# Kernel tuning notes

Hardware: AMD Instinct MI355X
Metric: run time of the kernel (lower is better)

The kernel has to match this reference:

```python
import jax
import jax.numpy as jnp
from jax import lax
import numpy as np

D_MODEL = 1024
BATCH = 8
SEQ = 4096
DEPTH = 2

HEAD_DIM = 64
ROT_DIM = HEAD_DIM // 4
ROPE_THETA = 500000.0
NORM_EPS = 1e-6
NEG_INF = -1e30
ATTN_SCALE = HEAD_DIM ** -0.5
Q_CHUNK = 32

N_BRANCH = 3
BRANCH_HEADS = 8
BRANCH_WIDTH = BRANCH_HEADS * HEAD_DIM

DIL_PATTERNS = ((128, 1), (512, 4), (2048, 16))
N_GROUPS_A = len(DIL_PATTERNS)

IDX_HEADS = 8
IDX_DIM = 64
IDX_ROT = IDX_DIM // 4
IDX_TOPK_MAX = 256

MOBA_BLOCK = 256
MOBA_TOPK = 3

A_QKV_COLS = 3 * N_GROUPS_A * BRANCH_WIDTH
B_QKV_COLS = 3 * BRANCH_WIDTH
IDX_Q_COLS = IDX_HEADS * IDX_DIM
IDX_K_COLS = IDX_DIM
IDX_W_COLS = IDX_HEADS
C_QKV_COLS = 3 * BRANCH_WIDTH
SILU_GATE_COLS = N_BRANCH * BRANCH_WIDTH
MERGE_GATE_COLS = N_BRANCH * D_MODEL
IN_COLS = (A_QKV_COLS, B_QKV_COLS, IDX_Q_COLS, IDX_K_COLS, IDX_W_COLS,
           C_QKV_COLS, SILU_GATE_COLS, MERGE_GATE_COLS)
N_IN = sum(IN_COLS)
SPLIT_POINTS = tuple(int(c) for c in np.cumsum(IN_COLS)[:-1])


def rms_norm(x, g):
    xf = x.astype(jnp.float32)
    y = xf * lax.rsqrt(jnp.mean(xf * xf, axis=-1, keepdims=True) + NORM_EPS)
    return (y * g.astype(jnp.float32)).astype(x.dtype)


def rope_tables(positions, rot_dim):
    inv = ROPE_THETA ** (-jnp.arange(0, rot_dim, 2, dtype=jnp.float32) / rot_dim)
    ang = positions.astype(jnp.float32)[..., None] * inv
    return jnp.cos(ang)[:, :, None, :], jnp.sin(ang)[:, :, None, :]


def partial_rope(x, cos, sin):
    half = cos.shape[-1]
    xf = x.astype(jnp.float32)
    x1, x2, rest = xf[..., :half], xf[..., half:2 * half], xf[..., 2 * half:]
    out = jnp.concatenate([x1 * cos - x2 * sin, x2 * cos + x1 * sin, rest], axis=-1)
    return out.astype(x.dtype)


def banded_attention(q, k, v, band):
    N, n, dh = q.shape
    nb = -(-n // band)
    pad = nb * band - n
    qb = jnp.pad(q, ((0, 0), (0, pad), (0, 0))).reshape(N, nb, band, dh)
    kp = jnp.pad(k, ((0, 0), (band, pad), (0, 0)))
    vp = jnp.pad(v, ((0, 0), (band, pad), (0, 0)))

    def windows(t):
        return jnp.concatenate([t[:, :-band].reshape(N, nb, band, dh),
                                t[:, band:].reshape(N, nb, band, dh)], axis=2)

    kw, vw = windows(kp), windows(vp)
    s = jnp.einsum('nbqd,nbkd->nbqk', qb, kw, preferred_element_type=jnp.float32) * ATTN_SCALE
    i = jnp.arange(band)[:, None]
    j = jnp.arange(2 * band)[None, :]
    dist = i + band - j
    blk = jnp.arange(nb)[:, None, None]
    valid = (dist >= 0) & (dist <= band) & ((blk > 0) | (j >= band))
    s = jnp.where(valid, s, NEG_INF)
    m = jnp.max(s, axis=-1, keepdims=True)
    p = jnp.exp(s - m)
    den = jnp.sum(p, axis=-1, keepdims=True)
    o = jnp.einsum('nbqk,nbkd->nbqd', (p / den).astype(v.dtype), vw)
    lse = (m + jnp.log(den))[..., 0]
    return o.reshape(N, nb * band, dh)[:, :n], lse.reshape(N, nb * band)[:, :n]


def dilated_attention(q, k, v):
    B, S, _, dh = q.shape
    H = BRANCH_HEADS
    q = q.reshape(B, S, N_GROUPS_A, H, dh)
    k = k.reshape(B, S, N_GROUPS_A, H, dh)
    v = v.reshape(B, S, N_GROUPS_A, H, dh)
    outs, lses = [], []
    for g, (window, dil) in enumerate(DIL_PATTERNS):
        n = S // dil

        def fold(t):
            return t[:, :, g].reshape(B, n, dil, H, dh).transpose(0, 2, 3, 1, 4).reshape(B * dil * H, n, dh)

        o, lse = banded_attention(fold(q), fold(k), fold(v), window // dil)
        outs.append(o.reshape(B, dil, H, n, dh).transpose(0, 3, 1, 2, 4).reshape(B, S, H, dh))
        lses.append(lse.reshape(B, dil, H, n).transpose(0, 3, 1, 2).reshape(B, S, H))
    o = jnp.stack(outs, axis=2)
    wts = jax.nn.softmax(jnp.stack(lses, axis=2), axis=2)
    return jnp.einsum('bsgh,bsghd->bshd', wts.astype(o.dtype), o)


def dsa_attention(q, k, v, q_idx, k_idx, w_idx):
    B, S, H, dh = q.shape
    topk = min(IDX_TOPK_MAX, S // 4)
    b_i = jnp.arange(B)[:, None, None]
    s_pos = jnp.arange(S)
    k_idx32 = k_idx.astype(jnp.float32)

    def chunk(c):
        t0 = c * Q_CHUNK
        qc = lax.dynamic_slice_in_dim(q, t0, Q_CHUNK, axis=1)
        qi = lax.dynamic_slice_in_dim(q_idx, t0, Q_CHUNK, axis=1).astype(jnp.float32)
        wi = lax.dynamic_slice_in_dim(w_idx, t0, Q_CHUNK, axis=1).astype(jnp.float32)
        t = t0 + jnp.arange(Q_CHUNK)
        logits = jnp.einsum('bqhd,bsd->bqhs', qi, k_idx32) * (IDX_DIM ** -0.5)
        score = jnp.einsum('bqh,bqhs->bqs', wi * (IDX_HEADS ** -0.5), jax.nn.relu(logits))
        score = jnp.where(s_pos[None, None, :] <= t[None, :, None], score, NEG_INF)
        _, idx = lax.top_k(score, topk)
        ok = idx <= t[None, :, None]
        ks = k[b_i, idx]
        vs = v[b_i, idx]
        s = jnp.einsum('bqhd,bqkhd->bqhk', qc, ks, preferred_element_type=jnp.float32) * ATTN_SCALE
        s = jnp.where(ok[:, :, None, :], s, NEG_INF)
        p = jax.nn.softmax(s, axis=-1)
        return jnp.einsum('bqhk,bqkhd->bqhd', p.astype(v.dtype), vs)

    out = lax.map(chunk, jnp.arange(S // Q_CHUNK))
    return out.transpose(1, 0, 2, 3, 4).reshape(B, S, H, dh)


def moba_attention(q, k, v):
    B, S, H, dh = q.shape
    nblk = -(-S // MOBA_BLOCK)
    pad = nblk * MOBA_BLOCK - S
    kp = jnp.pad(k, ((0, 0), (0, pad), (0, 0), (0, 0)))
    vp = jnp.pad(v, ((0, 0), (0, pad), (0, 0), (0, 0)))
    kb = kp.reshape(B, nblk, MOBA_BLOCK, H, dh).transpose(0, 3, 1, 2, 4)
    vb = vp.reshape(B, nblk, MOBA_BLOCK, H, dh).transpose(0, 3, 1, 2, 4)
    kmean = jnp.mean(kb.astype(jnp.float32), axis=3)
    topb = min(MOBA_TOPK, nblk - 1)
    b_i = jnp.arange(B)[:, None, None, None]
    h_i = jnp.arange(H)[None, :, None, None]
    blk_ids = jnp.arange(nblk)
    in_blk = jnp.arange(MOBA_BLOCK)

    def chunk(c):
        t0 = c * Q_CHUNK
        qc = lax.dynamic_slice_in_dim(q, t0, Q_CHUNK, axis=1).transpose(0, 2, 1, 3)
        t = t0 + jnp.arange(Q_CHUNK)
        own = t0 // MOBA_BLOCK
        k_own = lax.dynamic_index_in_dim(kb, own, axis=2, keepdims=False)
        v_own = lax.dynamic_index_in_dim(vb, own, axis=2, keepdims=False)
        s_own = jnp.einsum('bhqd,bhkd->bhqk', qc, k_own, preferred_element_type=jnp.float32) * ATTN_SCALE
        causal = (own * MOBA_BLOCK + in_blk)[None, :] <= t[:, None]
        s_own = jnp.where(causal, s_own, NEG_INF)
        if topb > 0:
            gate = jnp.einsum('bhqd,bhnd->bhqn', qc.astype(jnp.float32), kmean)
            gate = jnp.where(blk_ids < own, gate, NEG_INF)
            _, bidx = lax.top_k(gate, topb)
            okb = bidx < own
            ks = kb[b_i, h_i, bidx]
            vs = vb[b_i, h_i, bidx]
            s_sel = jnp.einsum('bhqd,bhqnkd->bhqnk', qc, ks, preferred_element_type=jnp.float32) * ATTN_SCALE
            s_sel = jnp.where(okb[..., None], s_sel, NEG_INF).reshape(B, H, Q_CHUNK, topb * MOBA_BLOCK)
            p = jax.nn.softmax(jnp.concatenate([s_sel, s_own], axis=-1), axis=-1).astype(v.dtype)
            p_sel = p[..., :topb * MOBA_BLOCK].reshape(B, H, Q_CHUNK, topb, MOBA_BLOCK)
            p_own = p[..., topb * MOBA_BLOCK:]
            o = (jnp.einsum('bhqnk,bhqnkd->bhqd', p_sel, vs)
                 + jnp.einsum('bhqk,bhkd->bhqd', p_own, v_own))
        else:
            p_own = jax.nn.softmax(s_own, axis=-1).astype(v.dtype)
            o = jnp.einsum('bhqk,bhkd->bhqd', p_own, v_own)
        return o.transpose(0, 2, 1, 3)

    out = lax.map(chunk, jnp.arange(S // Q_CHUNK))
    return out.transpose(1, 0, 2, 3, 4).reshape(B, S, H, dh)


def hybrid_layer(x, cos, sin, cos_i, sin_i, norm_g, w_in, qk_g, w_br, w_out):
    B, S, _ = x.shape
    h = rms_norm(x, norm_g)
    proj = jnp.einsum('bsd,dc->bsc', h, w_in)
    a_qkv, b_qkv, q_idx, k_idx, w_idx, c_qkv, z, g = jnp.split(proj, SPLIT_POINTS, axis=-1)

    def heads(t, n_heads):
        t = t.reshape(B, S, 3, n_heads, HEAD_DIM)
        return t[:, :, 0], t[:, :, 1], t[:, :, 2]

    def prep_qk(q, k, mixer):
        q = partial_rope(rms_norm(q, qk_g[mixer, 0]), cos, sin)
        k = partial_rope(rms_norm(k, qk_g[mixer, 1]), cos, sin)
        return q, k

    qa, ka, va = heads(a_qkv, N_GROUPS_A * BRANCH_HEADS)
    qa, ka = prep_qk(qa, ka, 0)
    o_a = dilated_attention(qa, ka, va)

    qb, kb, vb = heads(b_qkv, BRANCH_HEADS)
    qb, kb = prep_qk(qb, kb, 1)
    q_idx = partial_rope(q_idx.reshape(B, S, IDX_HEADS, IDX_DIM), cos_i, sin_i)
    k_idx = partial_rope(k_idx[:, :, None, :], cos_i, sin_i)[:, :, 0]
    o_b = dsa_attention(qb, kb, vb, q_idx, k_idx, w_idx)

    qc, kc, vc = heads(c_qkv, BRANCH_HEADS)
    qc, kc = prep_qk(qc, kc, 2)
    o_c = moba_attention(qc, kc, vc)

    o = jnp.stack([o_a, o_b, o_c], axis=2).reshape(B, S, N_BRANCH, BRANCH_WIDTH)
    o = o * jax.nn.silu(z.reshape(B, S, N_BRANCH, BRANCH_WIDTH))
    y = jnp.einsum('bsnc,ncd->bsnd', o, w_br)
    gate = jax.nn.sigmoid(g.reshape(B, S, N_BRANCH, D_MODEL))
    merged = jnp.sum(gate * y, axis=2)
    return x + jnp.einsum('bsd,de->bse', merged, w_out)


def setup_inputs(seed: int = 0) -> dict:
    key = jax.random.key(seed)
    ks = jax.random.split(key, 7)
    x = jax.random.normal(ks[0], (BATCH, SEQ, D_MODEL), jnp.float32)
    offsets = jax.random.randint(ks[1], (BATCH, 1), 0, 2048, dtype=jnp.int32)
    positions = (offsets + jnp.arange(SEQ, dtype=jnp.int32)[None, :]).astype(jnp.int32)
    norm_g = 1.0 + 0.1 * jax.random.normal(ks[2], (DEPTH, D_MODEL), jnp.float32)
    w_in = jax.random.normal(ks[3], (DEPTH, D_MODEL, N_IN), jnp.float32) * (D_MODEL ** -0.5)
    qk_g = 1.0 + 0.1 * jax.random.normal(ks[4], (DEPTH, N_BRANCH, 2, HEAD_DIM), jnp.float32)
    w_br = jax.random.normal(ks[5], (DEPTH, N_BRANCH, BRANCH_WIDTH, D_MODEL), jnp.float32) * (BRANCH_WIDTH ** -0.5)
    w_out = jax.random.normal(ks[6], (DEPTH, D_MODEL, D_MODEL), jnp.float32) * (D_MODEL ** -0.5)
    return {'x': x, 'positions': positions, 'norm_g': norm_g, 'w_in': w_in,
            'qk_g': qk_g, 'w_br': w_br, 'w_out': w_out}


def reference(x, positions, norm_g, w_in, qk_g, w_br, w_out):
    cos, sin = rope_tables(positions, ROT_DIM)
    cos_i, sin_i = rope_tables(positions, IDX_ROT)
    for layer in range(DEPTH):
        x = hybrid_layer(x, cos, sin, cos_i, sin_i, norm_g[layer], w_in[layer],
                         qk_g[layer], w_br[layer], w_out[layer])
    return x
```

## Files before the change

kernel.hip:

```cpp
#include <hip/hip_runtime.h>
#include <hip/hip_cooperative_groups.h>
#include <cstdio>
#include <cstdint>
namespace cg = cooperative_groups;
#define ATTN_LDS 0

typedef unsigned short bf16_t;
typedef short bf16x8 __attribute__((ext_vector_type(8)));
typedef short s16x4 __attribute__((ext_vector_type(4)));
typedef float f32x4 __attribute__((ext_vector_type(4)));
typedef float f32x16 __attribute__((ext_vector_type(16)));
typedef unsigned u32x4 __attribute__((ext_vector_type(4)));
typedef unsigned u32x2 __attribute__((ext_vector_type(2)));
#define DI __device__ __forceinline__

constexpr int S = 4096, DM = 1024, NB = 8, DEPTH = 2;
constexpr int NIN = 12872, NPAD = 13056;
constexpr int BG = 4, TG = BG * S, NGRP = NB / BG;
constexpr int NTHREADS = 512;
constexpr int SHM_BYTES = 131072;
constexpr float QSCALE = 0.125f * 1.4426950408889634f;
constexpr float LN2F = 0.6931471805599453f;
constexpr int SEL_CAP = 768;

constexpr size_t al256(size_t x) { return (x + 255) & ~(size_t)255; }
constexpr size_t OFF_WTIN = 0;
constexpr size_t OFF_WTBR = OFF_WTIN + al256((size_t)NPAD * DM * 2);
constexpr size_t OFF_WTOUT = OFF_WTBR + al256((size_t)DEPTH * 3 * DM * 512 * 2);
constexpr size_t OFF_CS = OFF_WTOUT + al256((size_t)DEPTH * DM * DM * 2);
constexpr size_t OFF_XB = OFF_CS + al256((size_t)NB * S * 8 * 8);
constexpr size_t OFF_OA = OFF_XB;
constexpr size_t OFF_SS = OFF_XB + al256((size_t)3 * TG * 512 * 2);
constexpr size_t OFF_QA = OFF_SS + al256((size_t)TG * 8 * 4);
constexpr size_t OFF_KA = OFF_QA + al256((size_t)TG * 1536 * 2);
constexpr size_t OFF_VA = OFF_KA + al256((size_t)TG * 1536 * 2);
constexpr size_t OFF_MF = OFF_QA;
constexpr size_t OFF_MB = OFF_VA;
constexpr size_t OFF_QB = OFF_VA + al256((size_t)TG * 1536 * 2);
constexpr size_t OFF_KB = OFF_QB + al256((size_t)TG * 512 * 2);
constexpr size_t OFF_VB = OFF_KB + al256((size_t)TG * 512 * 2);
constexpr size_t OFF_QC = OFF_VB + al256((size_t)TG * 512 * 2);
constexpr size_t OFF_KC = OFF_QC + al256((size_t)TG * 512 * 2);
constexpr size_t OFF_VC = OFF_KC + al256((size_t)TG * 512 * 2);
constexpr size_t OFF_IQ = OFF_VC + al256((size_t)TG * 512 * 2);
constexpr size_t OFF_IK = OFF_IQ + al256((size_t)TG * 512 * 2);
constexpr size_t OFF_IW = OFF_IK + al256((size_t)TG * 64 * 2);
constexpr size_t OFF_SZ = OFF_IW + al256((size_t)TG * 8 * 4);
constexpr size_t OFF_SG = OFF_SZ + al256((size_t)TG * 1536 * 2);
constexpr size_t OFF_LSE = OFF_SG + al256((size_t)TG * 3072 * 2);
constexpr size_t OFF_MASK = OFF_LSE + al256((size_t)3 * TG * 8 * 4);
constexpr size_t OFF_KM = OFF_MASK + al256((size_t)BG * S * (S / 8));
static_assert((size_t)TG * DM * 4 <= (size_t)2 * TG * 1536 * 2 && (size_t)TG * DM * 2 <= (size_t)TG * 1536 * 2, "overlay sizes");
constexpr size_t OFF_BAR = OFF_KM + al256((size_t)BG * 8 * 16 * 64 * 2 * 2);
constexpr size_t WS_NEED = OFF_BAR + 256;

struct Params {
    const float* x; const int* pos; const float* norm_g; const float* w_in; const float* qk_g; const float* w_br; const float* w_out;
    float* out; char* ws; int dupmask; int pad_;
};

DI int ltid() { int t = threadIdx.x; asm volatile("" : "+v"(t)); return t; }
DI unsigned cvt_pk_bf16(float lo, float hi) { unsigned r; asm volatile("v_cvt_pk_bf16_f32 %0, %1, %2" : "=v"(r) : "v"(lo), "v"(hi)); return r; }
DI bf16_t f2bf(float x) { return (bf16_t)(cvt_pk_bf16(x, 0.f) & 0xffffu); }
DI float bf2f(bf16_t v) { return __uint_as_float(((unsigned)v) << 16); }
DI float fexp2(float x) { return __builtin_amdgcn_exp2f(x); }
DI float shx(float v, int mask) { const int l = ltid() & 63; return __int_as_float(__builtin_amdgcn_ds_bpermute((l ^ mask) << 2, __float_as_int(v))); }
DI float wave_sum(float v) { for (int o = 32; o > 0; o >>= 1) v += shx(v, o); return v; }
DI int f2sort(float f) { int i = __float_as_int(f); return i ^ ((i >> 31) & 0x7fffffff); }
DI float sort2f(int i) { return __int_as_float(i ^ ((i >> 31) & 0x7fffffff)); }
#define MFMA32(a, b, c) __builtin_amdgcn_mfma_f32_32x32x16_bf16((a), (b), (c), 0, 0, 0)
#define MFMA16(a, b, c) __builtin_amdgcn_mfma_f32_16x16x32_bf16((a), (b), (c), 0, 0, 0)

DI void grid_barrier(unsigned* cnt, unsigned& target, unsigned G) {
    __syncthreads();
    target += G;
    if (threadIdx.x == 0) {
        __threadfence();
        __hip_atomic_fetch_add(cnt, 1u, __ATOMIC_RELAXED, __HIP_MEMORY_SCOPE_AGENT);
        while (__hip_atomic_load(cnt, __ATOMIC_RELAXED, __HIP_MEMORY_SCOPE_AGENT) < target) __builtin_amdgcn_s_sleep(2);
        __threadfence();
    }
    __syncthreads();
}

DI int src_col_of_group(int hg) { return hg <= 104 ? hg * 64 : (hg <= 200 ? 6728 + (hg - 105) * 64 : 6720); }

DI void convert_tile(const float* src, int ld_src, int k0, int n_src0, int n_valid, const float* kscale, bf16_t* dst, int ld_dst, int n_dst0, float* tl  ) {
    const int tid = ltid();
    __syncthreads();
#pragma unroll
    for (int i = 0; i < 8; ++i) {
        int e = tid + i * 512, kk = e >> 6, nn = e & 63;
        float v = 0.f;
        if (nn < n_valid) { v = src[(size_t)(k0 + kk) * ld_src + n_src0 + nn]; if (kscale) v *= kscale[k0 + kk]; }
        tl[kk * 65 + nn] = v;
    }
    __syncthreads();
#pragma unroll
    for (int i = 0; i < 4; ++i) {
        int e = tid + i * 512, nn = e >> 5, kp = (e & 31) * 2;
        unsigned w = cvt_pk_bf16(tl[kp * 65 + nn], tl[(kp + 1) * 65 + nn]);
        *(unsigned*)(dst + (size_t)(n_dst0 + nn) * ld_dst + k0 + kp) = w;
    }
}

DI void xprep_tokens(const float* xsrc  , bf16_t* xb, float* ss, int tok_begin, int tok_end) {
    const int lane = ltid() & 63, wid = ltid() >> 6;
    for (int t = tok_begin + wid; t < tok_end; t += 8) {
        const float* xr = xsrc + (size_t)t * DM;
        float sum = 0.f;
#pragma unroll
        for (int i = 0; i < 4; ++i) {
            f32x4 v = *(const f32x4*)(xr + i * 256 + lane * 4);
            sum += v[0] * v[0] + v[1] * v[1] + v[2] * v[2] + v[3] * v[3];
            u32x2 w; w[0] = cvt_pk_bf16(v[0], v[1]); w[1] = cvt_pk_bf16(v[2], v[3]);
            *(u32x2*)(xb + (size_t)t * DM + i * 256 + lane * 4) = w;
        }
        sum = wave_sum(sum);
        if (lane < 8) ss[(size_t)t * 8 + lane] = lane == 0 ? sum : 0.f;
    }
}

DI void convert_win_tile(const Params& p, int l, int it, float* tl) {
    const int hg = it / 16, kt = it % 16;
    const int nvalid = hg <= 200 ? 64 : (hg == 201 ? 8 : 0);
    convert_tile(p.w_in + (size_t)l * DM * NIN, NIN, kt * 64, src_col_of_group(hg), nvalid, p.norm_g + l * DM, (bf16_t*)(p.ws + OFF_WTIN), DM, hg * 64, tl);
}
DI void phase_prep(const Params& p, char* shm) {
    char* ws = p.ws;
    const int G = gridDim.x, bid = blockIdx.x, tid = ltid();
    float2* cs = (float2*)(ws + OFF_CS);
    for (int e = bid * NTHREADS + tid; e < NB * S * 8; e += G * NTHREADS) {
        int i = e & 7, t = e >> 3;
        float inv = powf(500000.0f, -(float)(2 * i) / 16.0f);
        float ang = (float)p.pos[t] * inv;
        double rev = (double)ang * 0.15915494309189535;
        rev -= floor(rev);
        float rf = (float)rev;
        cs[e] = make_float2(__builtin_amdgcn_cosf(rf), __builtin_amdgcn_sinf(rf));
    }
    float* tl = (float*)shm;
    const int n_in_tiles = 16 * 204, n_br_tiles = DEPTH * 3 * 8 * 16, n_out_tiles = DEPTH * 16 * 16;
    for (int it = bid; it < n_in_tiles + n_br_tiles + n_out_tiles; it += G) {
        if (it < n_in_tiles) {
            convert_win_tile(p, 0, it, tl);
        } else if (it < n_in_tiles + n_br_tiles) {
            int r = it - n_in_tiles; int ln = r / 128, q = r % 128, kt = q / 16, nt = q % 16;
            convert_tile(p.w_br + (size_t)ln * 512 * DM, DM, kt * 64, nt * 64, 64, nullptr, (bf16_t*)(ws + OFF_WTBR) + (size_t)ln * DM * 512, 512, nt * 64, tl);
        } else {
            int r = it - n_in_tiles - n_br_tiles; int l = r / 256, q = r % 256, kt = q / 16, nt = q % 16;
            convert_tile(p.w_out + (size_t)l * DM * DM, DM, kt * 64, nt * 64, 64, nullptr, (bf16_t*)(ws + OFF_WTOUT) + (size_t)l * DM * DM, DM, nt * 64, tl);
        }
    }
    int per = (TG + G - 1) / G;
    int tb = bid * per, te = tb + per < TG ? tb + per : TG;
    xprep_tokens(p.x, (bf16_t*)(ws + OFF_XB), (float*)(ws + OFF_SS), tb, te);
}

constexpr int BM = 256, BK = 64, HALF = 128, NXCD = 8, WGM = 8, HT = HALF * BK;
DI int lds_byte(int r, int c) { int st = (r >> 4) * 2 + (c >> 5), rr = r & 15, cc = c & 31, ob = rr * 64 + cc * 2; return st * 1024 + (ob ^ (((ob >> 9) & 1) << 5)); }
DI void stage_rc(int b, int& R, int& C) { int st = b / 1024, sb = b % 1024, swz = sb ^ (((sb >> 9) & 1) << 5); R = (st >> 1) * 16 + swz / 64; C = (st & 1) * 32 + (swz % 64) / 2; }

#define SA(b, h) (shm + ((b) * 2 + (h)) * HT)
#define SB(b, h) (shm + (4 + (b) * 2 + (h)) * HT)
DI void glds16(const void* sbase, unsigned voff, unsigned lds_dst) {
    unsigned keep;
    asm volatile("s_mov_b32 %0, m0\n\ts_mov_b32 m0, %3\n\ts_nop 0\n\tglobal_load_lds_dwordx4 %1, %2\n\ts_mov_b32 m0, %0"
                 : "=&s"(keep) : "v"(voff), "s"(sbase), "s"(lds_dst) : "memory");
}
#define STAGE(P, BASE, LD, br, kt, VOFF) do { const bf16_t* _gp = (BASE) + (size_t)(br) * (LD) + (size_t)(kt) * BK; \
    const unsigned _l0 = (unsigned)(size_t)(P) + wbase16; \
    glds16(_gp, VOFF[0], _l0); glds16(_gp, VOFF[1], _l0 + 8192u); } while (0)
#define LDA(dst, b, h) _Pragma("unroll") for (int m = 0; m < 4; ++m) _Pragma("unroll") for (int k = 0; k < 2; ++k) \
    dst[m][k] = *reinterpret_cast<const bf16x8*>((char*)SA(b, h) + lds_byte(wr * 64 + m * 16 + fr, k * 32 + fq * 8))
#define LDB(dst, b, h) _Pragma("unroll") for (int n = 0; n < 2; ++n) _Pragma("unroll") for (int k = 0; k < 2; ++k) \
    dst[n][k] = *reinterpret_cast<const bf16x8*>((char*)SB(b, h) + lds_byte(wc * 32 + n * 16 + fr, k * 32 + fq * 8))
#define MMA(ai, bj, At, Bt_) do { __builtin_amdgcn_s_setprio(1); \
    _Pragma("unroll") for (int m = 0; m < 4; ++m) _Pragma("unroll") for (int n = 0; n < 2; ++n) _Pragma("unroll") for (int k = 0; k < 2; ++k) \
      acc[ai][bj][m][n] = MFMA16(At[m][k], Bt_[n][k], acc[ai][bj][m][n]); \
    __builtin_amdgcn_s_setprio(0); } while (0)
#define WAIT_V(n) asm volatile("s_waitcnt vmcnt(" #n ")" ::: "memory")
#define WAIT_L(n) asm volatile("s_waitcnt lgkmcnt(" #n ")" ::: "memory")
#define BAR __builtin_amdgcn_s_barrier()
#define SCHED __builtin_amdgcn_sched_barrier(0)

DI int fold_tok(int rho, int sh) { const int b = rho >> 12, rb = rho & (S - 1); return (b << 12) + (((rb & ((S >> sh) - 1)) << sh) + (rb >> (12 - sh))); }
template <bool FOLD, class Epi>
DI void gemm_phase(const bf16_t* __restrict__ Abase, int lda, size_t a_sub, int M, const bf16_t* __restrict__ Bbase, int ldb, size_t b_sub, int N, int K, int nsub,
                   Epi& epi, __attribute__((address_space(3))) bf16_t* shm) {
    const int nM = M / BM, nN = N / BM, nwg = nM * nN;
    const int wid = ltid() >> 6, lane = ltid() & 63, wr = wid >> 2, wc = wid & 3, fr = lane & 15, fq = lane >> 4;
    const int nt = K / BK;
    unsigned voffA[2], voffB0[2], voffB1[2];
    const unsigned wbase16 = __builtin_amdgcn_readfirstlane((ltid() & ~63u) * 16u);
#pragma unroll
    for (int i = 0; i < 2; ++i) { int r_, c_; stage_rc(ltid() * 16 + i * 8192, r_, c_); voffA[i] = (unsigned)(r_ * lda + c_) * 2u; }
    for (int L = blockIdx.x; L < nwg; L += gridDim.x) {
        int wgid = L;
        { int q = nwg / NXCD, r = nwg % NXCD, xcd = wgid % NXCD, off = wgid / NXCD; wgid = (xcd < r ? xcd * (q + 1) : r * (q + 1) + (xcd - r) * q) + off; }
        const int nig = WGM * nN, gid = wgid / nig, fm = gid * WGM, gsz = min(nM - fm, WGM);
        const int pm = fm + ((wgid % nig) % gsz), pn = (wgid % nig) / gsz, brow = pm * BM, bcol = pn * BM;
        {
            const int sh = (FOLD && pm < 18) ? 2 * ((pm % 6) >> 1) : 0;
            const int t_ = ltid();
#pragma unroll
            for (int i = 0; i < 2; ++i) {
                int r_, c_; stage_rc(t_ * 16 + i * 8192, r_, c_);
                voffB0[i] = (unsigned)(fold_tok(bcol + r_, sh) * ldb + c_) * 2u;
                voffB1[i] = (unsigned)(fold_tok(bcol + HALF + r_, sh) * ldb + c_) * 2u;
            }
        }
        for (int sub = 0; sub < nsub; ++sub) {
            const bf16_t* A = Abase + (size_t)sub * a_sub;
            const bf16_t* Bt = Bbase + (size_t)sub * b_sub;
            f32x4 acc[2][2][4][2] = {};
            bf16x8 At[4][2], B0[2][2], B1[2][2];
            STAGE(SB(0, 0), Bt, ldb, 0, 0, voffB0); STAGE(SA(0, 0), A, lda, brow, 0, voffA);
            STAGE(SB(0, 1), Bt, ldb, 0, 0, voffB1); STAGE(SA(0, 1), A, lda, brow + HALF, 0, voffA);
            if (wr == 1) BAR;
            WAIT_V(4); BAR;
            STAGE(SB(1, 0), Bt, ldb, 0, 1, voffB0); STAGE(SA(1, 0), A, lda, brow, 1, voffA); STAGE(SB(1, 1), Bt, ldb, 0, 1, voffB1);
            WAIT_V(6); BAR;
            for (int t = 0; t < nt - 2; t += 2) {
                LDB(B0, 0, 0); SCHED; LDA(At, 0, 0); STAGE(SA(1, 1), A, lda, brow + HALF, t + 1, voffA);
                WAIT_L(8); BAR; WAIT_L(0); MMA(0, 0, At, B0); BAR; SCHED;
                LDB(B1, 0, 1); STAGE(SB(0, 0), Bt, ldb, 0, t + 2, voffB0);
                BAR; WAIT_L(0); MMA(0, 1, At, B1); BAR;
                LDA(At, 0, 1); STAGE(SA(0, 0), A, lda, brow, t + 2, voffA);
                BAR; WAIT_L(0); MMA(1, 0, At, B0); BAR; SCHED;
                STAGE(SB(0, 1), Bt, ldb, 0, t + 2, voffB1);
                WAIT_V(6); BAR; MMA(1, 1, At, B1); BAR;
                LDB(B0, 1, 0); SCHED; LDA(At, 1, 0); STAGE(SA(0, 1), A, lda, brow + HALF, t + 2, voffA);
                WAIT_L(8); BAR; WAIT_L(0); MMA(0, 0, At, B0); BAR; SCHED;
                LDB(B1, 1, 1); STAGE(SB(1, 0), Bt, ldb, 0, t + 3, voffB0);
                BAR; WAIT_L(0); MMA(0, 1, At, B1); BAR;
                LDA(At, 1, 1); STAGE(SA(1, 0), A, lda, brow, t + 3, voffA);
                BAR; WAIT_L(0); MMA(1, 0, At, B0); BAR; SCHED;
                STAGE(SB(1, 1), Bt, ldb, 0, t + 3, voffB1);
                WAIT_V(6); BAR; MMA(1, 1, At, B1); BAR;
            }
            { LDB(B0, 0, 0); LDA(At, 0, 0); STAGE(SA(1, 1), A, lda, brow + HALF, nt - 1, voffA);
              BAR; WAIT_L(0); MMA(0, 0, At, B0); BAR;
              LDB(B1, 0, 1); BAR; WAIT_L(0); MMA(0, 1, At, B1); BAR;
              LDA(At, 0, 1); WAIT_V(4); BAR; WAIT_L(0); MMA(1, 0, At, B0); MMA(1, 1, At, B1); BAR; }
            { LDB(B0, 1, 0); LDA(At, 1, 0); WAIT_V(2); BAR; WAIT_L(0); MMA(0, 0, At, B0); BAR;
              LDB(B1, 1, 1); WAIT_V(0); BAR; WAIT_L(0); MMA(0, 1, At, B1); BAR;
              LDA(At, 1, 1); BAR; WAIT_L(0); MMA(1, 0, At, B0); MMA(1, 1, At, B1); BAR; }
            if (wr == 0) BAR;
            { int t2 = ltid();
              const int wid2 = t2 >> 6, lane2 = t2 & 63;
              epi(acc, brow, bcol, sub, wid2 >> 2, wid2 & 3, lane2 & 15, lane2 >> 4); }
        }
    }
}

struct EpiIn {
    const Params* p; int layer; int gtok0;
    DI void operator()(const f32x4 (&acc)[2][2][4][2], int brow, int bcol, int sub, int wr, int wc, int fr, int fq) const {
        char* ws = p->ws;
        const float* ss = (const float*)(ws + OFF_SS);
        const float2* cs = (const float2*)(ws + OFF_CS);
        const int lane = ltid() & 63;
#pragma unroll
        for (int bj = 0; bj < 2; ++bj)
#pragma unroll
            for (int n = 0; n < 2; ++n) {
                const int rho = bcol + bj * 128 + wc * 32 + n * 16 + fr;
                const int pm_ = brow >> 8;
                const int shf = pm_ < 18 ? 2 * ((pm_ % 6) >> 1) : 0;
                const int tl = fold_tok(rho, shf);
                const f32x4 s0 = *(const f32x4*)(ss + (size_t)tl * 8), s1 = *(const f32x4*)(ss + (size_t)tl * 8 + 4);
                const float rstd = rsqrtf((s0[0] + s0[1] + s0[2] + s0[3] + s1[0] + s1[1] + s1[2] + s1[3]) * (1.0f / DM) + 1e-6f);
                const int bl = tl >> 12, s = tl & (S - 1), rb = rho & (S - 1);
                const int tg = gtok0 + tl;
#pragma unroll
                for (int ai = 0; ai < 2; ++ai) {
                    const int hg = (brow + ai * 128 + wr * 64) >> 6;
                    float v[16];
#pragma unroll
                    for (int m = 0; m < 4; ++m)
#pragma unroll
                        for (int j = 0; j < 4; ++j) v[m * 4 + j] = acc[ai][bj][m][n][j] * rstd;
                    int kind;
                    int mixer = 0, isk = 0, hh = 0, H = 8; size_t qoff = 0, koff = 0, voff = 0;
                    if (hg < 72) { mixer = 0; H = 24; qoff = OFF_QA; koff = OFF_KA; voff = OFF_VA; kind = hg < 48 ? 0 : 1; isk = hg >= 24; hh = hg % 24; }
                    else if (hg < 96) { mixer = 1; qoff = OFF_QB; koff = OFF_KB; voff = OFF_VB; kind = hg < 88 ? 0 : 1; isk = hg >= 80; hh = (hg - 72) & 7; }
                    else if (hg < 105) { kind = 2; isk = hg == 104; hh = hg - 96; }
                    else if (hg < 129) { mixer = 2; qoff = OFF_QC; koff = OFF_KC; voff = OFF_VC; kind = hg < 121 ? 0 : 1; isk = hg >= 113; hh = (hg - 105) & 7; }
                    else if (hg < 153) kind = 3;
                    else if (hg < 201) kind = 4;
                    else kind = hg == 201 ? 5 : 6;

                    if (kind == 0 || kind == 2) {
                        if (kind == 0) {
                            float sq = 0.f;
#pragma unroll
                            for (int i = 0; i < 16; ++i) sq += v[i] * v[i];
                            sq += shx(sq, 16); sq += shx(sq, 32);
                            const float rn = rsqrtf(sq * (1.0f / 64) + 1e-6f);
                            const float* gq = p->qk_g + ((size_t)(layer * 3 + mixer) * 2 + isk) * 64;
#pragma unroll
                            for (int m = 0; m < 4; ++m) {
                                const f32x4 g4 = *(const f32x4*)(gq + m * 16 + fq * 4);
#pragma unroll
                                for (int j = 0; j < 4; ++j) v[m * 4 + j] *= rn * g4[j];
                            }
                        }
                        {
                            const int ib = (fq & 1) * 4;
                            const f32x4 c01 = *(const f32x4*)(cs + (size_t)tg * 8 + ib), c23 = *(const f32x4*)(cs + (size_t)tg * 8 + ib + 2);
                            const float cj[4] = {c01[0], c01[2], c23[0], c23[2]}, sj[4] = {c01[1], c01[3], c23[1], c23[3]};
#pragma unroll
                            for (int j = 0; j < 4; ++j) {
                                const float mine = v[j], other = shx(mine, 32);
                                v[j] = fq < 2 ? mine * cj[j] - other * sj[j] : mine * cj[j] + other * sj[j];
                            }
                        }
                        bf16_t* dst;
                        if (kind == 0) {
                            const float sc = isk ? 1.0f : QSCALE;
#pragma unroll
                            for (int i = 0; i < 16; ++i) v[i] *= sc;
                            if (isk) dst = (bf16_t*)(ws + koff) + ((size_t)(bl * H + hh) * 128 + (rb >> 5)) * 2048 + (size_t)(rb & 31) * 8;
                            else dst = (bf16_t*)(ws + qoff) + ((size_t)(bl * H + hh) * S + rb) * 64;
                        } else {
                            dst = isk ? (bf16_t*)(ws + OFF_IK) + (size_t)tl * 64 : (bf16_t*)(ws + OFF_IQ) + ((size_t)(bl * 8 + hh) * S + s) * 64;
                        }
                        const bool kfrag = kind == 0 && isk;
#pragma unroll
                        for (int m = 0; m < 4; ++m) {
                            u32x2 w; w[0] = cvt_pk_bf16(v[m * 4], v[m * 4 + 1]); w[1] = cvt_pk_bf16(v[m * 4 + 2], v[m * 4 + 3]);
                            if (kfrag) *(u32x2*)(dst + (m * 64 + (fq >> 1) * 32) * 8 + (fq & 1) * 4) = w;
                            else *(u32x2*)(dst + m * 16 + fq * 4) = w;
                        }
                    } else if (kind == 1) {
                        const int k5 = rb & 31;
                        bf16_t* dst = (bf16_t*)(ws + voff) + ((size_t)(bl * H + hh) * 128 + (rb >> 5)) * 2048 + ((k5 >> 4) * 64 + ((k5 >> 2) & 1) * 32) * 8 + ((k5 >> 3) & 1) * 4 + (k5 & 3);
#pragma unroll
                        for (int m = 0; m < 4; ++m)
#pragma unroll
                            for (int j = 0; j < 4; ++j) dst[((m >> 1) * 128 + (m & 1) * 16 + fq * 4 + j) * 8] = f2bf(v[m * 4 + j]);
                    } else if (kind == 3 || kind == 4) {
                        bf16_t* dst = kind == 3 ? (bf16_t*)(ws + OFF_SZ) + (size_t)tl * 1536 + (hg - 129) * 64 : (bf16_t*)(ws + OFF_SG) + (size_t)tl * 3072 + (hg - 153) * 64;
#pragma unroll
                        for (int i = 0; i < 16; ++i) { const float sg = 1.0f / (1.0f + __expf(-v[i])); v[i] = kind == 3 ? v[i] * sg : sg; }
#pragma unroll
                        for (int m = 0; m < 4; ++m) {
                            u32x2 w; w[0] = cvt_pk_bf16(v[m * 4], v[m * 4 + 1]); w[1] = cvt_pk_bf16(v[m * 4 + 2], v[m * 4 + 3]);
                            *(u32x2*)(dst + m * 16 + fq * 4) = w;
                        }
                    } else if (kind == 5) {
                        if (fq < 2) { f32x4 o = {v[0], v[1], v[2], v[3]}; *(f32x4*)((float*)(ws + OFF_IW) + (size_t)tl * 8 + fq * 4) = o; }
                    }
                }
            }
        (void)lane; (void)sub;
    }
};

struct EpiBr {
    const Params* p;
    DI void operator()(const f32x4 (&acc)[2][2][4][2], int brow, int bcol, int sub, int wr, int wc, int fr, int fq) const {
        char* ws = p->ws;
        const bf16_t* sg = (const bf16_t*)(ws + OFF_SG);
        float* mf = (float*)(ws + OFF_MF);
        bf16_t* mb = (bf16_t*)(ws + OFF_MB);
#pragma unroll
        for (int bj = 0; bj < 2; ++bj)
#pragma unroll
            for (int n = 0; n < 2; ++n) {
                const int tl = bcol + bj * 128 + wc * 32 + n * 16 + fr;
#pragma unroll
                for (int ai = 0; ai < 2; ++ai)
#pragma unroll
                    for (int m = 0; m < 4; ++m) {
                        const int e = brow + ai * 128 + wr * 64 + m * 16 + fq * 4;
                        const u32x2 gw = *(const u32x2*)(sg + (size_t)tl * 3072 + sub * 1024 + e);
                        f32x4 g4 = {__uint_as_float(gw[0] << 16), __uint_as_float(gw[0] & 0xffff0000u), __uint_as_float(gw[1] << 16), __uint_as_float(gw[1] & 0xffff0000u)};
                        f32x4 r = acc[ai][bj][m][n] * g4;
                        float* mp = mf + (size_t)tl * DM + e;
                        if (sub > 0) r += *(const f32x4*)mp;
                        if (sub < 2) *(f32x4*)mp = r;
                        else { u32x2 w; w[0] = cvt_pk_bf16(r[0], r[1]); w[1] = cvt_pk_bf16(r[2], r[3]); *(u32x2*)(mb + (size_t)tl * DM + e) = w; }
                    }
                asm volatile("" ::: "memory");
            }
    }
};

struct EpiOut {
    const Params* p; int layer; int gtok0; bool st;
    DI void operator()(const f32x4 (&acc)[2][2][4][2], int brow, int bcol, int sub, int wr, int wc, int fr, int fq) const {
        char* ws = p->ws;
        const float* xin = layer == 0 ? p->x : p->out;
        bf16_t* xb = (bf16_t*)(ws + OFF_XB);
        float* ss = (float*)(ws + OFF_SS);
#pragma unroll
        for (int bj = 0; bj < 2; ++bj)
#pragma unroll
            for (int n = 0; n < 2; ++n) {
                const int tl = bcol + bj * 128 + wc * 32 + n * 16 + fr;
                const size_t tg = (size_t)gtok0 + tl;
                float sq = 0.f;
#pragma unroll
                for (int ai = 0; ai < 2; ++ai)
#pragma unroll
                    for (int m = 0; m < 4; ++m) {
                        const int e = brow + ai * 128 + wr * 64 + m * 16 + fq * 4;
                        f32x4 r = *(const f32x4*)(xin + tg * DM + e) + acc[ai][bj][m][n];
                        if (st) *(f32x4*)(p->out + tg * DM + e) = r;
                    }
            }
        (void)sub;
    }
};

DI void select_chunk(const Params& p, int bl, int c, char* shm) {
    char* ws = p.ws;
    const bf16_t* IQ = (const bf16_t*)(ws + OFF_IQ);
    const bf16_t* IK = (const bf16_t*)(ws + OFF_IK);
    const float* IW = (const float*)(ws + OFF_IW);
    unsigned* hist = (unsigned*)shm; unsigned* bits = (unsigned*)(shm + 16384);
    int* ctl = (int*)(shm + 24576); int* cnt = ctl, *mn = ctl + 16, *mx = ctl + 32, *bsel = ctl + 48, *needp = ctl + 64;
    u32x2* list = (u32x2*)(shm + 32768);
    const int tid = ltid(), lane = tid & 63, w = tid >> 6, q = lane & 15, g = lane >> 4;
    const int t0 = c * 16, tq = t0 + q;
    __syncthreads();
    for (int i = tid; i < 16 * 256 + 16 * 128; i += NTHREADS) hist[i] = 0;
    if (tid < 16) { cnt[tid] = 0; mn[tid] = 0x7fffffff; mx[tid] = (int)0x80000000; }
    bf16x8 qf[8][2]; float wq[8];
#pragma unroll
    for (int hd = 0; hd < 8; ++hd) {
        const bf16_t* qp = IQ + ((size_t)(bl * 8 + hd) * S + tq) * 64 + g * 8;
        qf[hd][0] = *(const bf16x8*)qp; qf[hd][1] = *(const bf16x8*)(qp + 32);
        wq[hd] = IW[(size_t)(bl * S + tq) * 8 + hd];
    }
    auto loadk = [&](int kt, bf16x8& k0, bf16x8& k1) {
        const bf16_t* kp = IK + ((size_t)bl * S + kt * 16 + q) * 64 + g * 8;
        k0 = *(const bf16x8*)kp; k1 = *(const bf16x8*)(kp + 32);
    };
    auto compute = [&](const bf16x8& k0, const bf16x8& k1) -> f32x4 {
        f32x4 sc = {0.f, 0.f, 0.f, 0.f};
#pragma unroll
        for (int hd = 0; hd < 8; ++hd) {
            f32x4 a = {0.f, 0.f, 0.f, 0.f};
            a = MFMA16(k0, qf[hd][0], a); a = MFMA16(k1, qf[hd][1], a);
#pragma unroll
            for (int j = 0; j < 4; ++j) sc[j] += wq[hd] * fmaxf(a[j], 0.f);
        }
        return sc;
    };
#define SEL_PASS(BODY) do { \
        bf16x8 ka0, ka1, kb0, kb1; int kt = w; \
        if (kt <= c) loadk(kt, ka0, ka1); \
        if (kt + 8 <= c) loadk(kt + 8, kb0, kb1); \
        for (; kt <= c; kt += 16) { \
            { const f32x4 sc = compute(ka0, ka1); if (kt + 16 <= c) loadk(kt + 16, ka0, ka1); const int ktc = kt; BODY } \
            if (kt + 8 <= c) { const f32x4 sc = compute(kb0, kb1); if (kt + 24 <= c) loadk(kt + 24, kb0, kb1); const int ktc = kt + 8; BODY } \
        } } while (0)
    __syncthreads();
    {
        float lo = 3.0e38f, hi = -3.0e38f;
        SEL_PASS({
            _Pragma("unroll") for (int j = 0; j < 4; ++j) if (ktc * 16 + 4 * g + j <= tq) { lo = fminf(lo, sc[j]); hi = fmaxf(hi, sc[j]); }
        });
        lo = fminf(lo, shx(lo, 16)); lo = fminf(lo, shx(lo, 32));
        hi = fmaxf(hi, shx(hi, 16)); hi = fmaxf(hi, shx(hi, 32));
        if (g == 0) { atomicMin(&mn[q], f2sort(lo)); atomicMax(&mx[q], f2sort(hi)); }
    }
    __syncthreads();
    const float rlo = sort2f(mn[q]), rhi = sort2f(mx[q]);
    const float rscale = rhi > rlo ? 256.0f / (rhi - rlo) : 0.f;
    SEL_PASS({
        _Pragma("unroll") for (int j = 0; j < 4; ++j) if (ktc * 16 + 4 * g + j <= tq) {
            int b = (int)((sc[j] - rlo) * rscale); b = b > 255 ? 255 : (b < 0 ? 0 : b);
            atomicAdd(&hist[q * 256 + b], 1u);
        }
    });
    __syncthreads();
    {
        const int row = tid >> 5, i = tid & 31;
        unsigned c8[8]; unsigned tot = 0;
#pragma unroll
        for (int k = 0; k < 8; ++k) { c8[k] = hist[row * 256 + i * 8 + k]; tot += c8[k]; }
        unsigned above = 0;
        {
            unsigned run = tot;
#pragma unroll
            for (int o = 1; o < 32; o <<= 1) { const int l_ = tid & 63; unsigned v = (unsigned)__builtin_amdgcn_ds_bpermute(((l_ + o) & 63) << 2, (int)run); if (i + o < 32) run += v; }
            above = run - tot;
        }
        const int trow = t0 + row; const unsigned need = trow + 1 < 256 ? trow + 1 : 256;
        if (above < need && above + tot >= need) {
            unsigned a = above;
#pragma unroll
            for (int k = 7; k >= 0; --k) { if (a < need && a + c8[k] >= need) { bsel[row] = i * 8 + k; needp[row] = (int)(need - a); } a += c8[k]; }
        }
    }
    __syncthreads();
    const int bstar = bsel[q];
    SEL_PASS({
        unsigned nib = 0;
        _Pragma("unroll") for (int j = 0; j < 4; ++j) if (ktc * 16 + 4 * g + j <= tq) {
            int b = (int)((sc[j] - rlo) * rscale); b = b > 255 ? 255 : (b < 0 ? 0 : b);
            if (b > bstar) nib |= 1u << j;
            else if (b == bstar) { int pos = atomicAdd(&cnt[q], 1); if (pos < SEL_CAP) { u32x2 e; e[0] = (unsigned)f2sort(sc[j]) ^ 0x80000000u; e[1] = ktc * 16 + 4 * g + j; list[q * SEL_CAP + pos] = e; } }
        }
        if (nib) atomicOr(&bits[q * 128 + (ktc >> 1)], nib << ((ktc & 1) * 16 + 4 * g));
    });
    __syncthreads();
    {
        const int row = tid >> 5, i = tid & 31;
        int n = cnt[row]; n = n < SEL_CAP ? n : SEL_CAP;
        const int need = needp[row];
        for (int a = i; a < n; a += 32) {
            const u32x2 ea = list[row * SEL_CAP + a];
            int rank = 0;
            for (int b = 0; b < n; ++b) { const u32x2 eb = list[row * SEL_CAP + b]; rank += (eb[0] > ea[0]) || (eb[0] == ea[0] && eb[1] < ea[1]); }
            if (rank < need) atomicOr(&bits[row * 128 + (ea[1] >> 5)], 1u << (ea[1] & 31));
        }
    }
    __syncthreads();
    unsigned* mask = (unsigned*)(ws + OFF_MASK) + ((size_t)bl * S + t0) * 128;
    for (int i = tid; i < 16 * 128; i += NTHREADS) mask[i] = bits[i];
}

DI void kmean_item(const Params& p, int bl, int h, int n, char* shm) {
    char* ws = p.ws;
    const bf16_t* K = (const bf16_t*)(ws + OFF_KC) + ((size_t)(bl * 8 + h) * 128 + n * 8) * 2048;
    float* red = (float*)shm;
    const int tid = ltid(), d = tid & 63, part = tid >> 6;
    float s = 0.f;
    for (int k = 0; k < 32; ++k) s += bf2f(K[(size_t)part * 2048 + ((d >> 4) * 64 + ((d >> 3) & 1) * 32 + k) * 8 + (d & 7)]);
    __syncthreads();
    red[part * 64 + d] = s;
    __syncthreads();
    if (tid < 64) {
        float t = 0.f;
        for (int k = 0; k < 8; ++k) t += red[k * 64 + tid];
        t *= (1.0f / 256);
        bf16_t hi = f2bf(t); bf16_t lo = f2bf(t - bf2f(hi));
        bf16_t* km = (bf16_t*)(ws + OFF_KM) + (((size_t)(bl * 8 + h) * 16 + n) * 2) * 64;
        km[tid] = hi; km[64 + tid] = lo;
    }
}

struct AttnAcc { f32x16 o0, o1; float nb, l; };
DI void attn_init(AttnAcc& a, float nb) {
    float z = 0.f; asm volatile("" : "+v"(z));
#pragma unroll
    for (int i = 0; i < 16; ++i) { a.o0[i] = z; a.o1[i] = z; }
    a.nb = nb + z; a.l = z;
}
DI float attn_bound(const bf16x8 (&qf)[4], const float* gk) {
    float qs = 0.f;
#pragma unroll
    for (int kk = 0; kk < 4; ++kk)
#pragma unroll
        for (int e = 0; e < 8; ++e) { const float v = bf2f((bf16_t)qf[kk][e]); qs += v * v; }
    qs += shx(qs, 32);
    float gm = fabsf(gk[ltid() & 63]);
    for (int o = 32; o > 0; o >>= 1) gm = fmaxf(gm, shx(gm, o));
    return sqrtf(qs) * gm * 8.1f;
}
struct KVFrag { bf16x8 k[4]; bf16x8 v[2][2]; };
DI void kv_load(KVFrag& f, const bf16_t* Kt, const bf16_t* Vt, int lane) {
#pragma unroll
    for (int kk = 0; kk < 4; ++kk) f.k[kk] = *(const bf16x8*)(Kt + (kk * 64 + lane) * 8);
#pragma unroll
    for (int db = 0; db < 2; ++db)
#pragma unroll
        for (int u = 0; u < 2; ++u) f.v[db][u] = *(const bf16x8*)(Vt + ((db * 2 + u) * 64 + lane) * 8);
}
DI void attn_step(AttnAcc& a, const KVFrag& f, const bf16x8 (&qf)[4], unsigned vm) {
    f32x16 st;
#pragma unroll
    for (int i = 0; i < 16; ++i) st[i] = -a.nb;
#pragma unroll
    for (int kk = 0; kk < 4; ++kk) st = MFMA32(f.k[kk], qf[kk], st);
    float pv[16];
#pragma unroll
    for (int i = 0; i < 16; ++i) pv[i] = fexp2(st[i]);
    if (__ballot(vm != 0xffffu) != 0ull) {
#pragma unroll
        for (int i = 0; i < 16; ++i) pv[i] = __int_as_float(__float_as_int(pv[i]) & __builtin_amdgcn_sbfe((int)vm, i, 1));
    }
    a.l += ((pv[0] + pv[1]) + (pv[2] + pv[3])) + ((pv[4] + pv[5]) + (pv[6] + pv[7])) + (((pv[8] + pv[9]) + (pv[10] + pv[11])) + ((pv[12] + pv[13]) + (pv[14] + pv[15])));
    u32x4 p0, p1;
#pragma unroll
    for (int i = 0; i < 4; ++i) { p0[i] = cvt_pk_bf16(pv[2 * i], pv[2 * i + 1]); p1[i] = cvt_pk_bf16(pv[8 + 2 * i], pv[8 + 2 * i + 1]); }
    const bf16x8 pf0 = __builtin_bit_cast(bf16x8, p0), pf1 = __builtin_bit_cast(bf16x8, p1);
    a.o0 = MFMA32(f.v[0][0], pf0, a.o0); a.o0 = MFMA32(f.v[0][1], pf1, a.o0);
    a.o1 = MFMA32(f.v[1][0], pf0, a.o1); a.o1 = MFMA32(f.v[1][1], pf1, a.o1);
}
DI void load_q(bf16x8 (&qf)[4], const bf16_t* Qrow, int h) {
#pragma unroll
    for (int kk = 0; kk < 4; ++kk) qf[kk] = *(const bf16x8*)(Qrow + kk * 16 + h * 8);
}
DI int koff(int i, int h) { return 8 * (i >> 2) + 4 * h + (i & 3); }

DI void attn_a_item(const Params& p, int layer, int bl, int hh, int rb) {
    char* ws = p.ws;
    const int lane = ltid() & 63, w = ltid() >> 6, r = lane & 31, h = lane >> 5;
    const int g = hh >> 3, sh = 2 * g, n = S >> sh;
    const int row0 = rb * 256 + w * 32;
    const int rr = row0 / n, m0 = row0 % n;
    const bf16_t* Q = (const bf16_t*)(ws + OFF_QA) + (size_t)(bl * 24 + hh) * S * 64;
    const bf16_t* K = (const bf16_t*)(ws + OFF_KA) + (size_t)(bl * 24 + hh) * S * 64;
    const bf16_t* Vt = (const bf16_t*)(ws + OFF_VA) + (size_t)(bl * 24 + hh) * 64 * S;
    bf16x8 qf[4]; load_q(qf, Q + (size_t)(row0 + r) * 64, h);
    AttnAcc a; attn_init(a, attn_bound(qf, p.qk_g + ((size_t)(layer * 3 + 0) * 2 + 1) * 64));
    const int kfirst = m0 >= 128 ? 0 : (128 - m0) / 32;
    const int tile0 = (rr * n + m0 - 128) / 32 + 0;
    KVFrag f; kv_load(f, K + (size_t)(tile0 + kfirst) * 2048, Vt + (size_t)(tile0 + kfirst) * 2048, lane);
    for (int k = kfirst; k < 5; ++k) {
        KVFrag fn; const int kn = k + 1 < 5 ? k + 1 : k;
        kv_load(fn, K + (size_t)(tile0 + kn) * 2048, Vt + (size_t)(tile0 + kn) * 2048, lane);
        const int mk0 = m0 - 128 + 32 * k;
        unsigned vm = 0xffffu;
        if (k == 0 || k == 4) {
            vm = 0;
#pragma unroll
            for (int i = 0; i < 16; ++i) { const int d = (m0 + r) - (mk0 + koff(i, h)); if (d >= 0 && d <= 128) vm |= 1u << i; }
        }
        attn_step(a, f, qf, vm);
        f = fn;
    }
    const float l = a.l + shx(a.l, 32);
    const float inv = 1.0f / l;
    const int s = ((m0 + r) << sh) + rr;
    const size_t tl = (size_t)bl * S + s;
    bf16_t* o = (bf16_t*)(ws + OFF_OA) + ((size_t)g * TG + tl) * 512 + (hh & 7) * 64;
#pragma unroll
    for (int q4 = 0; q4 < 4; ++q4) {
        u32x2 w0, w1;
        w0[0] = cvt_pk_bf16(a.o0[q4 * 4] * inv, a.o0[q4 * 4 + 1] * inv); w0[1] = cvt_pk_bf16(a.o0[q4 * 4 + 2] * inv, a.o0[q4 * 4 + 3] * inv);
        w1[0] = cvt_pk_bf16(a.o1[q4 * 4] * inv, a.o1[q4 * 4 + 1] * inv); w1[1] = cvt_pk_bf16(a.o1[q4 * 4 + 2] * inv, a.o1[q4 * 4 + 3] * inv);
        *(u32x2*)(o + 8 * q4 + 4 * h) = w0; *(u32x2*)(o + 32 + 8 * q4 + 4 * h) = w1;
    }
    if (h == 0) ((float*)(ws + OFF_LSE))[((size_t)g * TG + tl) * 8 + (hh & 7)] = (a.nb + __log2f(l)) * LN2F;
}

DI void attn_store_gated(const Params& p, const AttnAcc& a, size_t tl, int col0, int h, bool st) {
    const float l = a.l + shx(a.l, 32);
    const float inv = 1.0f / l;
    bf16_t* z = (bf16_t*)(p.ws + OFF_SZ) + tl * 1536 + col0;
#pragma unroll
    for (int q4 = 0; q4 < 4; ++q4) {
#pragma unroll
        for (int db = 0; db < 2; ++db) {
            bf16_t* zp = z + db * 32 + 8 * q4 + 4 * h;
            const u32x2 zw = *(const u32x2*)zp;
            const float z0 = __uint_as_float(zw[0] << 16), z1 = __uint_as_float(zw[0] & 0xffff0000u), z2 = __uint_as_float(zw[1] << 16), z3 = __uint_as_float(zw[1] & 0xffff0000u);
            const f32x16& o = db ? a.o1 : a.o0;
            u32x2 wv; wv[0] = cvt_pk_bf16(o[q4 * 4] * inv * z0, o[q4 * 4 + 1] * inv * z1); wv[1] = cvt_pk_bf16(o[q4 * 4 + 2] * inv * z2, o[q4 * 4 + 3] * inv * z3);
            if (st) *(u32x2*)zp = wv;
        }
    }
}

DI void attn_b_item(const Params& p, int layer, int bl, int hd, int qb, bool st) {
    char* ws = p.ws;
    const int lane = ltid() & 63, w = ltid() >> 6, r = lane & 31, h = lane >> 5;
    const int q0 = qb * 256 + w * 32;
    const bf16_t* Q = (const bf16_t*)(ws + OFF_QB) + (size_t)(bl * 8 + hd) * S * 64;
    const bf16_t* K = (const bf16_t*)(ws + OFF_KB) + (size_t)(bl * 8 + hd) * S * 64;
    const bf16_t* Vt = (const bf16_t*)(ws + OFF_VB) + (size_t)(bl * 8 + hd) * 64 * S;
    const unsigned* mrow = (const unsigned*)(ws + OFF_MASK) + ((size_t)bl * S + q0 + r) * 128;
    bf16x8 qf[4]; load_q(qf, Q + (size_t)(q0 + r) * 64, h);
    AttnAcc a; attn_init(a, attn_bound(qf, p.qk_g + ((size_t)(layer * 3 + 1) * 2 + 1) * 64));
    const int nkt = q0 / 32 + 1;
    KVFrag f; kv_load(f, K, Vt, lane);
    unsigned mw = mrow[0];
    for (int kt = 0; kt < nkt; ++kt) {
        KVFrag fn; unsigned mwn = 0;
        const int ktn = kt + 1 < nkt ? kt + 1 : kt;
        kv_load(fn, K + (size_t)ktn * 2048, Vt + (size_t)ktn * 2048, lane); mwn = mrow[ktn];
        const unsigned ws4 = mw >> (4 * h);
        const unsigned vm = (ws4 & 0xfu) | ((ws4 >> 4) & 0xf0u) | ((ws4 >> 8) & 0xf00u) | ((ws4 >> 12) & 0xf000u);
        attn_step(a, f, qf, vm);
        f = fn; mw = mwn;
    }
    attn_store_gated(p, a, (size_t)bl * S + q0 + r, 512 + hd * 64, h, st);
}

DI void attn_c_item(const Params& p, int layer, int bl, int hd, int qb, bool st) {
    char* ws = p.ws;
    const int lane = ltid() & 63, w = ltid() >> 6, r = lane & 31, h = lane >> 5;
    const int q0 = qb * 256 + w * 32, own = qb;
    const bf16_t* Q = (const bf16_t*)(ws + OFF_QC) + (size_t)(bl * 8 + hd) * S * 64;
    const bf16_t* K = (const bf16_t*)(ws + OFF_KC) + (size_t)(bl * 8 + hd) * S * 64;
    const bf16_t* Vt = (const bf16_t*)(ws + OFF_VC) + (size_t)(bl * 8 + hd) * 64 * S;
    bf16x8 qf[4]; load_q(qf, Q + (size_t)(q0 + r) * 64, h);
    unsigned sel = 0;
    if (own > 0) {
        const bf16_t* km = (const bf16_t*)(ws + OFF_KM) + (((size_t)(bl * 8 + hd) * 16 + (r & 15)) * 2) * 64;
        f32x16 gt;
#pragma unroll
        for (int i = 0; i < 16; ++i) gt[i] = 0.f;
#pragma unroll
        for (int kk = 0; kk < 4; ++kk) {
            bf16x8 ahi = *(const bf16x8*)(km + kk * 16 + h * 8), alo = *(const bf16x8*)(km + 64 + kk * 16 + h * 8);
            if (r >= 16) { ahi = (bf16x8){0, 0, 0, 0, 0, 0, 0, 0}; alo = ahi; }
            gt = MFMA32(ahi, qf[kk], gt); gt = MFMA32(alo, qf[kk], gt);
        }
        float gl[16];
#pragma unroll
        for (int i = 0; i < 8; ++i) {
            const float mine = gt[i], oth = shx(mine, 32);
            const int blk_mine = 8 * (i >> 2) + 4 * h + (i & 3), blk_oth = 8 * (i >> 2) + 4 * (1 - h) + (i & 3);
            (void)blk_mine; (void)blk_oth;
            gl[8 * (i >> 2) + (i & 3)] = h == 0 ? mine : oth;
            gl[8 * (i >> 2) + 4 + (i & 3)] = h == 0 ? oth : mine;
        }
#pragma unroll
        for (int pick = 0; pick < 3; ++pick) {
            float best = -3.0e38f; int bi = -1;
#pragma unroll
            for (int nb = 0; nb < 16; ++nb) { const bool ok = nb < own && !((sel >> nb) & 1u); if (ok && gl[nb] > best) { best = gl[nb]; bi = nb; } }
            if (bi >= 0) sel |= 1u << bi;
        }
    }
    AttnAcc a; attn_init(a, attn_bound(qf, p.qk_g + ((size_t)(layer * 3 + 2) * 2 + 1) * 64));
    unsigned vis = 0;
    for (int nb = 0; nb < own; ++nb) if (__ballot((sel >> nb) & 1u) != 0ull) vis |= 1u << nb;
    const int ndiag = q0 / 32;
    int cb = vis ? __builtin_ctz(vis) : own, ct = cb * 8;
    unsigned rem = vis ? (vis & (vis - 1)) : 0u;
    KVFrag f; kv_load(f, K + (size_t)ct * 2048, Vt + (size_t)ct * 2048, lane);
    while (true) {
        int nb2 = cb, nt2 = ct + 1; unsigned rem2 = rem; bool last = false;
        if (cb < own) { if ((nt2 & 7) == 0) { if (rem2) { nb2 = __builtin_ctz(rem2); rem2 &= rem2 - 1; } else nb2 = own; nt2 = nb2 * 8; } }
        else if (nt2 > ndiag) { last = true; nt2 = ct; }
        KVFrag fn; kv_load(fn, K + (size_t)nt2 * 2048, Vt + (size_t)nt2 * 2048, lane);
        unsigned vm;
        if (cb < own) vm = ((sel >> cb) & 1u) ? 0xffffu : 0u;
        else if (ct == ndiag) {
            vm = 0;
#pragma unroll
            for (int i = 0; i < 16; ++i) if (koff(i, h) <= r) vm |= 1u << i;
        } else vm = 0xffffu;
        attn_step(a, f, qf, vm);
        if (last) break;
        f = fn; cb = nb2; ct = nt2; rem = rem2;
    }
    attn_store_gated(p, a, (size_t)bl * S + q0 + r, 1024 + hd * 64, h, st);
}

DI void attn_bc_item(const Params& p, int layer, int typ, int bl, int hd, int qb, bool st, char* shm) {
    char* ws = p.ws;
    const int tid = ltid(), lane = tid & 63, w = tid >> 6, r = lane & 31, h = lane >> 5;
    const int q0 = qb * 256 + w * 32, own = qb, ndiag = q0 / 32;
    const bf16_t* Q = (const bf16_t*)(ws + (typ ? OFF_QC : OFF_QB)) + (size_t)(bl * 8 + hd) * S * 64;
    const bf16_t* K = (const bf16_t*)(ws + (typ ? OFF_KC : OFF_KB)) + (size_t)(bl * 8 + hd) * S * 64;
    const bf16_t* Vt = (const bf16_t*)(ws + (typ ? OFF_VC : OFF_VB)) + (size_t)(bl * 8 + hd) * 64 * S;
    const unsigned* mrow = (const unsigned*)(ws + OFF_MASK) + ((size_t)bl * S + q0 + r) * 128;
    unsigned short* seq = (unsigned short*)(shm + 16384);
    unsigned* wvis = (unsigned*)(shm + 16896);
    bf16x8 qf[4]; load_q(qf, Q + (size_t)(q0 + r) * 64, h);
    unsigned sel = 0, vis = 0;
    if (typ == 1 && own > 0) {
        const bf16_t* km = (const bf16_t*)(ws + OFF_KM) + (((size_t)(bl * 8 + hd) * 16 + (r & 15)) * 2) * 64;
        f32x16 gt;
#pragma unroll
        for (int i = 0; i < 16; ++i) gt[i] = 0.f;
#pragma unroll
        for (int kk = 0; kk < 4; ++kk) {
            bf16x8 ahi = *(const bf16x8*)(km + kk * 16 + h * 8), alo = *(const bf16x8*)(km + 64 + kk * 16 + h * 8);
            if (r >= 16) { ahi = (bf16x8){0, 0, 0, 0, 0, 0, 0, 0}; alo = ahi; }
            gt = MFMA32(ahi, qf[kk], gt); gt = MFMA32(alo, qf[kk], gt);
        }
        float gl[16];
#pragma unroll
        for (int i = 0; i < 8; ++i) {
            const float mine = gt[i], oth = shx(mine, 32);
            gl[8 * (i >> 2) + (i & 3)] = h == 0 ? mine : oth;
            gl[8 * (i >> 2) + 4 + (i & 3)] = h == 0 ? oth : mine;
        }
#pragma unroll
        for (int pick = 0; pick < 3; ++pick) {
            float best = -3.0e38f; int bi = -1;
#pragma unroll
            for (int nb = 0; nb < 16; ++nb) { const bool ok = nb < own && !((sel >> nb) & 1u); if (ok && gl[nb] > best) { best = gl[nb]; bi = nb; } }
            if (bi >= 0) sel |= 1u << bi;
        }
        for (int nb = 0; nb < own; ++nb) if (__ballot((sel >> nb) & 1u) != 0ull) vis |= 1u << nb;
    }
    if (typ == 0) vis = (1u << own) - 1u;
    __syncthreads();
    if (lane == 0) wvis[w] = vis;
    __syncthreads();
    if (tid == 0) {
        unsigned bv = 0;
        for (int i = 0; i < 8; ++i) bv |= wvis[i];
        int n = 0;
        for (int nb = 0; nb < own; ++nb) if ((bv >> nb) & 1u) for (int k = 0; k < 8; ++k) seq[n++] = (unsigned short)(nb * 8 + k);
        for (int k = 0; k < 8; ++k) seq[n++] = (unsigned short)(own * 8 + k);
        seq[255] = (unsigned short)n;
    }
    __syncthreads();
    const int ntl = seq[255];
    const bf16_t* gsrc = (tid < 256 ? K : Vt) + (size_t)(tid & 255) * 8;
    char* lds_dst = shm + tid * 16;
    u32x4 R = *(const u32x4*)(gsrc + (size_t)seq[0] * 2048);
    *(u32x4*)lds_dst = R;
    if (ntl > 1) R = *(const u32x4*)(gsrc + (size_t)seq[1] * 2048);
    AttnAcc a; attn_init(a, attn_bound(qf, p.qk_g + ((size_t)(layer * 3 + 1 + typ) * 2 + 1) * 64));
    unsigned mw = typ == 0 ? mrow[seq[0]] : 0u;
    __syncthreads();
    for (int t = 0; t < ntl; ++t) {
        const int ct = seq[t], cb = ct >> 3;
        unsigned mwn = 0;
        if (typ == 0 && t + 1 < ntl) mwn = mrow[seq[t + 1]];
        const bool need = cb < own ? ((vis >> cb) & 1u) != 0u : ct <= ndiag;
        if (need) {
            const char* buf = shm + (t & 1) * 8192;
            KVFrag f;
#pragma unroll
            for (int kk = 0; kk < 4; ++kk) f.k[kk] = *(const bf16x8*)(buf + (kk * 64 + lane) * 16);
#pragma unroll
            for (int db = 0; db < 2; ++db)
#pragma unroll
                for (int u = 0; u < 2; ++u) f.v[db][u] = *(const bf16x8*)(buf + 4096 + ((db * 2 + u) * 64 + lane) * 16);
            unsigned vm;
            if (typ == 0) {
                const unsigned ws4 = mw >> (4 * h);
                vm = (ws4 & 0xfu) | ((ws4 >> 4) & 0xf0u) | ((ws4 >> 8) & 0xf00u) | ((ws4 >> 12) & 0xf000u);
            } else if (cb < own) vm = ((sel >> cb) & 1u) ? 0xffffu : 0u;
            else if (ct == ndiag) {
                vm = 0;
#pragma unroll
                for (int i = 0; i < 16; ++i) if (koff(i, h) <= r) vm |= 1u << i;
            } else vm = 0xffffu;
            attn_step(a, f, qf, vm);
        }
        if (t + 1 < ntl) {
            *(u32x4*)(lds_dst + ((t + 1) & 1) * 8192) = R;
            if (t + 2 < ntl) R = *(const u32x4*)(gsrc + (size_t)seq[t + 2] * 2048);
        }
        mw = mwn;
        __syncthreads();
    }
    attn_store_gated(p, a, (size_t)bl * S + q0 + r, (typ ? 1024 : 512) + hd * 64, h, st);
}

DI void merge_a_item(const Params& p, int item, bool st) {
    char* ws = p.ws;
    const int tid = ltid();
    const bf16_t* oa = (const bf16_t*)(ws + OFF_OA);
    const float* lse = (const float*)(ws + OFF_LSE);
    bf16_t* sz = (bf16_t*)(ws + OFF_SZ);
    for (int it = 0; it < 8; ++it) {
        const size_t tl = (size_t)item * 64 + it * 8 + (tid >> 6);
        const int c8 = (tid & 63) * 8, hd = c8 >> 6;
        const float l0 = lse[(0 * (size_t)TG + tl) * 8 + hd], l1 = lse[(1 * (size_t)TG + tl) * 8 + hd], l2 = lse[(2 * (size_t)TG + tl) * 8 + hd];
        const float mx = fmaxf(l0, fmaxf(l1, l2));
        float w0 = __expf(l0 - mx), w1 = __expf(l1 - mx), w2 = __expf(l2 - mx);
        const float inv = 1.0f / (w0 + w1 + w2); w0 *= inv; w1 *= inv; w2 *= inv;
        const u32x4 a0 = *(const u32x4*)(oa + (0 * (size_t)TG + tl) * 512 + c8), a1 = *(const u32x4*)(oa + (1 * (size_t)TG + tl) * 512 + c8), a2 = *(const u32x4*)(oa + (2 * (size_t)TG + tl) * 512 + c8);
        const u32x4 zz = *(const u32x4*)(sz + tl * 1536 + c8);
        u32x4 res;
#pragma unroll
        for (int k = 0; k < 4; ++k) {
            const float lo = (w0 * __uint_as_float(a0[k] << 16) + w1 * __uint_as_float(a1[k] << 16) + w2 * __uint_as_float(a2[k] << 16)) * __uint_as_float(zz[k] << 16);
            const float hi = (w0 * __uint_as_float(a0[k] & 0xffff0000u) + w1 * __uint_as_float(a1[k] & 0xffff0000u) + w2 * __uint_as_float(a2[k] & 0xffff0000u)) * __uint_as_float(zz[k] & 0xffff0000u);
            res[k] = cvt_pk_bf16(lo, hi);
        }
        if (st) *(u32x4*)(sz + tl * 1536 + c8) = res;
    }
}

DI int snake_item(int round, int G, int bid) { return (round & 1) ? round * G + (G - 1 - bid) : round * G + bid; }

__global__ void __launch_bounds__(NTHREADS) fwd_megakernel(Params p) {
    __shared__ __attribute__((aligned(16))) char shm_raw[SHM_BYTES];
    cg::grid_group grid = cg::this_grid();
    char* ws = p.ws;
    const int G = gridDim.x, bid = blockIdx.x;
    __attribute__((address_space(3))) bf16_t* shm_g = (__attribute__((address_space(3))) bf16_t*)shm_raw;

    unsigned* barcnt = (unsigned*)(ws + OFF_BAR);
    unsigned bartarget = 0;
    if (bid == 0 && threadIdx.x == 0) __hip_atomic_store(barcnt, 0u, __ATOMIC_RELAXED, __HIP_MEMORY_SCOPE_AGENT);
    phase_prep(p, shm_raw);
    if (p.dupmask & 64) { __syncthreads(); phase_prep(p, shm_raw); }
    grid.sync();

#define LAUNDER() do { } while (0)
    for (int layer = 0; layer < DEPTH; ++layer) {
        for (int grp = 0; grp < NGRP; ++grp) {
            const int gtok0 = grp * TG;
            LAUNDER();
            for (int rep = 0; rep <= (p.dupmask & 1); ++rep) {
                EpiIn epi{&p, layer, gtok0};
                gemm_phase<true>((const bf16_t*)(ws + OFF_WTIN), DM, 0, NPAD, (const bf16_t*)(ws + OFF_XB), DM, 0, TG, DM, 1, epi, shm_g);
            }
            grid_barrier(barcnt, bartarget, (unsigned)G);
            if (p.dupmask & 32) grid_barrier(barcnt, bartarget, (unsigned)G);
            LAUNDER();
            for (int rep = 0; rep <= ((p.dupmask >> 1) & 1); ++rep) {
                const int nsel = BG * 256;
                for (int rnd = 0;; ++rnd) {
                    const int it = snake_item(rnd, G, bid);
                    if (rnd * G >= nsel) break;
                    if (it < nsel) select_chunk(p, it % BG, 255 - it / BG, shm_raw);
                }
                for (int it = bid; it < BG * 24 * 16; it += G) attn_a_item(p, layer, it / (24 * 16), (it / 16) % 24, it % 16);
                for (int it = bid; it < BG * 8 * 16; it += G) kmean_item(p, it / 128, (it / 16) & 7, it & 15, shm_raw);
            }
            grid_barrier(barcnt, bartarget, (unsigned)G);
            if (p.dupmask & 32) grid_barrier(barcnt, bartarget, (unsigned)G);
            LAUNDER();
            for (int rep = ((p.dupmask >> 2) & 1); rep >= 0; --rep) {
                const bool st = rep == 0;
                const int nbc = 2 * BG * 8 * 16;
                for (int rnd = 0;; ++rnd) {
                    const int it = snake_item(rnd, G, bid);
                    if (rnd * G >= nbc) break;
                    if (it < nbc) {
                        const int qb = 15 - it / (2 * BG * 8), sub = it % (2 * BG * 8), typ = sub / (BG * 8), bl = (sub / 8) % BG, hd = sub & 7;
                        {
#if ATTN_LDS
                            attn_bc_item(p, layer, typ, bl, hd, qb, st, shm_raw);
#else
                            if (typ == 0) attn_b_item(p, layer, bl, hd, qb, st); else attn_c_item(p, layer, bl, hd, qb, st);
#endif
                        }
                    }
                }
                for (int it = bid; it < TG / 64; it += G) merge_a_item(p, it, st);
            }
            grid_barrier(barcnt, bartarget, (unsigned)G);
            if (p.dupmask & 32) grid_barrier(barcnt, bartarget, (unsigned)G);
            LAUNDER();
            for (int rep = 0; rep <= ((p.dupmask >> 3) & 1); ++rep) {
                EpiBr epi{&p};
                gemm_phase<false>((const bf16_t*)(ws + OFF_WTBR) + (size_t)layer * 3 * DM * 512, 512, (size_t)DM * 512, DM, (const bf16_t*)(ws + OFF_SZ), 1536, 512, TG, 512, 3, epi, shm_g);
            }
            grid_barrier(barcnt, bartarget, (unsigned)G);
            if (p.dupmask & 32) grid_barrier(barcnt, bartarget, (unsigned)G);
            LAUNDER();
            for (int rep = ((p.dupmask >> 4) & 1); rep >= 0; --rep) {
                EpiOut epi{&p, layer, gtok0, rep == 0};
                gemm_phase<false>((const bf16_t*)(ws + OFF_WTOUT) + (size_t)layer * DM * DM, DM, 0, DM, (const bf16_t*)(ws + OFF_MB), DM, 0, TG, DM, 1, epi, shm_g);
                if (rep == 0) {
                    const int nl = grp + 1 < NGRP ? layer : layer + 1, ng = grp + 1 < NGRP ? grp + 1 : 0;
                    if (nl < DEPTH) {
                        __syncthreads();
                        const float* xsrc = (nl == 0 ? p.x : (const float*)p.out) + (size_t)ng * TG * DM;
                        int per = (TG + G - 1) / G; int tb = bid * per, te = tb + per < TG ? tb + per : TG;
                        xprep_tokens(xsrc, (bf16_t*)(ws + OFF_XB), (float*)(ws + OFF_SS), tb, te);
                        if (nl != layer) for (int it = bid; it < 16 * 204; it += G) convert_win_tile(p, nl, it, (float*)shm_raw);
                    }
                }
            }
            grid_barrier(barcnt, bartarget, (unsigned)G);
            if (p.dupmask & 32) grid_barrier(barcnt, bartarget, (unsigned)G);
        }
    }
}

extern "C" void kernel_launch(void* const* d_in, const int* in_sizes, int n_in, void* d_out, int out_size, void* d_ws, size_t ws_size, hipStream_t stream) {
    static int grid_blocks = 0;
    if (!grid_blocks) {
        int dev = 0, cus = 0, per_cu = 0;
        hipGetDevice(&dev);
        hipDeviceGetAttribute(&cus, hipDeviceAttributeMultiprocessorCount, dev);
        hipOccupancyMaxActiveBlocksPerMultiprocessor(&per_cu, fwd_megakernel, NTHREADS, 0);
        if (per_cu > 1) per_cu = 1;
        grid_blocks = cus * per_cu;
    }
    if (ws_size < WS_NEED) { fprintf(stderr, "workspace too small: %zu < %zu\n", ws_size, (size_t)WS_NEED); return; }
#ifndef DUPMASK
#define DUPMASK 0
#endif
    Params p{};
    p.dupmask = DUPMASK; p.pad_ = 0;
    p.x = (const float*)d_in[0]; p.pos = (const int*)d_in[1]; p.norm_g = (const float*)d_in[2]; p.w_in = (const float*)d_in[3];
    p.qk_g = (const float*)d_in[4]; p.w_br = (const float*)d_in[5]; p.w_out = (const float*)d_in[6];
    p.out = (float*)d_out; p.ws = (char*)d_ws;
    void* args[] = {&p};
    hipError_t e = hipLaunchCooperativeKernel((void*)fwd_megakernel, dim3(grid_blocks), dim3(NTHREADS), args, 0, stream);
    if (e != hipSuccess) fprintf(stderr, "cooperative launch failed: %s (grid %d)\n", hipGetErrorString(e), grid_blocks);
}
```

Measured before the change: 5.959 ms.

## Add 64-row attention items, cross-tile GEMM prefetch, and vectorized epilogue stores

Switches branch B/C attention to a new 64-query-row item (attn_bc2_item) that processes two row blocks per K/V tile, with the per-tile schedule built as a bitmask. The GEMM loop now prefetches the next tile's first K-step before running the epilogue of the current tile, and the A-operand row order is permuted so the epilogue can write 16 contiguous elements per lane with wide stores. Attention also skips the max-shift when the score bound is small and double-buffers K/V fragments. The DUPMASK debug flags become compile-time constants. Together these aim to cut GEMM pipeline bubbles, attention K/V reloads and store instruction count, at the cost of more registers and considerably more code complexity.

```diff
diff --git a/kernel.hip b/kernel.hip
--- a/kernel.hip
+++ b/kernel.hip
@@ -4,6 +4,8 @@
 #include <cstdint>
 namespace cg = cooperative_groups;
 #define ATTN_LDS 0
+#define ATTN64 1
+#define DUPMASK 0
 
 typedef unsigned short bf16_t;
 typedef short bf16x8 __attribute__((ext_vector_type(8)));
@@ -194,31 +196,42 @@
     unsigned voffA[2], voffB0[2], voffB1[2];
     const unsigned wbase16 = __builtin_amdgcn_readfirstlane((ltid() & ~63u) * 16u);
 #pragma unroll
-    for (int i = 0; i < 2; ++i) { int r_, c_; stage_rc(ltid() * 16 + i * 8192, r_, c_); voffA[i] = (unsigned)(r_ * lda + c_) * 2u; }
-    for (int L = blockIdx.x; L < nwg; L += gridDim.x) {
-        int wgid = L;
+    for (int i = 0; i < 2; ++i) {
+        int r_, c_; stage_rc(ltid() * 16 + i * 8192, r_, c_);
+        const int x_ = r_ & 63, pr_ = (r_ & 64) + ((x_ & 15) >> 2) * 16 + (x_ >> 4) * 4 + (x_ & 3);
+        voffA[i] = (unsigned)(pr_ * lda + c_) * 2u;
+    }
+    int L = blockIdx.x, sub = 0, brow = 0, bcol = 0;
+    bool have = L < nwg, prefetched = false;
+    const bf16_t* A = Abase; const bf16_t* Bt = Bbase;
+    auto setup = [&](int L_, int sub_) {
+        int wgid = L_;
         { int q = nwg / NXCD, r = nwg % NXCD, xcd = wgid % NXCD, off = wgid / NXCD; wgid = (xcd < r ? xcd * (q + 1) : r * (q + 1) + (xcd - r) * q) + off; }
         const int nig = WGM * nN, gid = wgid / nig, fm = gid * WGM, gsz = min(nM - fm, WGM);
-        const int pm = fm + ((wgid % nig) % gsz), pn = (wgid % nig) / gsz, brow = pm * BM, bcol = pn * BM;
+        const int pm = fm + ((wgid % nig) % gsz), pn = (wgid % nig) / gsz;
+        brow = pm * BM; bcol = pn * BM;
+        const int sh = (FOLD && pm < 18) ? 2 * ((pm % 6) >> 1) : 0;
+        const int t_ = ltid();
+#pragma unroll
+        for (int i = 0; i < 2; ++i) {
+            int r_, c_; stage_rc(t_ * 16 + i * 8192, r_, c_);
+            voffB0[i] = (unsigned)(fold_tok(bcol + r_, sh) * ldb + c_) * 2u;
+            voffB1[i] = (unsigned)(fold_tok(bcol + HALF + r_, sh) * ldb + c_) * 2u;
+        }
+        A = Abase + (size_t)sub_ * a_sub; Bt = Bbase + (size_t)sub_ * b_sub;
+    };
+    while (have) {
         {
-            const int sh = (FOLD && pm < 18) ? 2 * ((pm % 6) >> 1) : 0;
-            const int t_ = ltid();
-#pragma unroll
-            for (int i = 0; i < 2; ++i) {
-                int r_, c_; stage_rc(t_ * 16 + i * 8192, r_, c_);
-                voffB0[i] = (unsigned)(fold_tok(bcol + r_, sh) * ldb + c_) * 2u;
-                voffB1[i] = (unsigned)(fold_tok(bcol + HALF + r_, sh) * ldb + c_) * 2u;
-            }
-        }
-        for (int sub = 0; sub < nsub; ++sub) {
-            const bf16_t* A = Abase + (size_t)sub * a_sub;
-            const bf16_t* Bt = Bbase + (size_t)sub * b_sub;
+            setup(L, sub);
             f32x4 acc[2][2][4][2] = {};
             bf16x8 At[4][2], B0[2][2], B1[2][2];
-            STAGE(SB(0, 0), Bt, ldb, 0, 0, voffB0); STAGE(SA(0, 0), A, lda, brow, 0, voffA);
-            STAGE(SB(0, 1), Bt, ldb, 0, 0, voffB1); STAGE(SA(0, 1), A, lda, brow + HALF, 0, voffA);
+            if (!prefetched) {
+                STAGE(SB(0, 0), Bt, ldb, 0, 0, voffB0); STAGE(SA(0, 0), A, lda, brow, 0, voffA);
+                STAGE(SB(0, 1), Bt, ldb, 0, 0, voffB1); STAGE(SA(0, 1), A, lda, brow + HALF, 0, voffA);
+            }
             if (wr == 1) BAR;
-            WAIT_V(4); BAR;
+            if (prefetched) WAIT_V(0); else WAIT_V(4);
+            BAR;
             STAGE(SB(1, 0), Bt, ldb, 0, 1, voffB0); STAGE(SA(1, 0), A, lda, brow, 1, voffA); STAGE(SB(1, 1), Bt, ldb, 0, 1, voffB1);
             WAIT_V(6); BAR;
             for (int t = 0; t < nt - 2; t += 2) {
@@ -247,9 +260,18 @@
               LDB(B1, 1, 1); WAIT_V(0); BAR; WAIT_L(0); MMA(0, 1, At, B1); BAR;
               LDA(At, 1, 1); BAR; WAIT_L(0); MMA(1, 0, At, B0); MMA(1, 1, At, B1); BAR; }
             if (wr == 0) BAR;
+            const int e_brow = brow, e_bcol = bcol, e_sub = sub;
+            if (++sub == nsub) { sub = 0; L += gridDim.x; }
+            have = L < nwg;
+            if (have) {
+                setup(L, sub);
+                STAGE(SB(0, 0), Bt, ldb, 0, 0, voffB0); STAGE(SA(0, 0), A, lda, brow, 0, voffA);
+                STAGE(SB(0, 1), Bt, ldb, 0, 0, voffB1); STAGE(SA(0, 1), A, lda, brow + HALF, 0, voffA);
+                prefetched = true;
+            }
             { int t2 = ltid();
               const int wid2 = t2 >> 6, lane2 = t2 & 63;
-              epi(acc, brow, bcol, sub, wid2 >> 2, wid2 & 3, lane2 & 15, lane2 >> 4); }
+              epi(acc, e_brow, e_bcol, e_sub, wid2 >> 2, wid2 & 3, lane2 & 15, lane2 >> 4); }
         }
     }
 }
@@ -297,60 +319,53 @@
 #pragma unroll
                             for (int i = 0; i < 16; ++i) sq += v[i] * v[i];
                             sq += shx(sq, 16); sq += shx(sq, 32);
-                            const float rn = rsqrtf(sq * (1.0f / 64) + 1e-6f);
-                            const float* gq = p->qk_g + ((size_t)(layer * 3 + mixer) * 2 + isk) * 64;
+                            const float rn = rsqrtf(sq * (1.0f / 64) + 1e-6f) * (isk ? 1.0f : QSCALE);
+                            const float* gq = p->qk_g + ((size_t)(layer * 3 + mixer) * 2 + isk) * 64 + fq * 16;
 #pragma unroll
                             for (int m = 0; m < 4; ++m) {
-                                const f32x4 g4 = *(const f32x4*)(gq + m * 16 + fq * 4);
+                                const f32x4 g4 = *(const f32x4*)(gq + m * 4);
 #pragma unroll
                                 for (int j = 0; j < 4; ++j) v[m * 4 + j] *= rn * g4[j];
                             }
                         }
-                        {
-                            const int ib = (fq & 1) * 4;
-                            const f32x4 c01 = *(const f32x4*)(cs + (size_t)tg * 8 + ib), c23 = *(const f32x4*)(cs + (size_t)tg * 8 + ib + 2);
-                            const float cj[4] = {c01[0], c01[2], c23[0], c23[2]}, sj[4] = {c01[1], c01[3], c23[1], c23[3]};
-#pragma unroll
-                            for (int j = 0; j < 4; ++j) {
-                                const float mine = v[j], other = shx(mine, 32);
-                                v[j] = fq < 2 ? mine * cj[j] - other * sj[j] : mine * cj[j] + other * sj[j];
+                        if (fq == 0) {
+                            const f32x4* cp = (const f32x4*)(cs + (size_t)tg * 8);
+#pragma unroll
+                            for (int i2 = 0; i2 < 4; ++i2) {
+                                const f32x4 c2 = cp[i2];
+                                const float x1a = v[2 * i2], x2a = v[8 + 2 * i2], x1b = v[2 * i2 + 1], x2b = v[8 + 2 * i2 + 1];
+                                v[2 * i2] = x1a * c2[0] - x2a * c2[1]; v[8 + 2 * i2] = x2a * c2[0] + x1a * c2[1];
+                                v[2 * i2 + 1] = x1b * c2[2] - x2b * c2[3]; v[8 + 2 * i2 + 1] = x2b * c2[2] + x1b * c2[3];
                             }
                         }
-                        bf16_t* dst;
-                        if (kind == 0) {
-                            const float sc = isk ? 1.0f : QSCALE;
-#pragma unroll
-                            for (int i = 0; i < 16; ++i) v[i] *= sc;
-                            if (isk) dst = (bf16_t*)(ws + koff) + ((size_t)(bl * H + hh) * 128 + (rb >> 5)) * 2048 + (size_t)(rb & 31) * 8;
-                            else dst = (bf16_t*)(ws + qoff) + ((size_t)(bl * H + hh) * S + rb) * 64;
+                        u32x4 w0, w1;
+#pragma unroll
+                        for (int i = 0; i < 4; ++i) { w0[i] = cvt_pk_bf16(v[2 * i], v[2 * i + 1]); w1[i] = cvt_pk_bf16(v[8 + 2 * i], v[8 + 2 * i + 1]); }
+                        if (kind == 0 && isk) {
+                            bf16_t* dst = (bf16_t*)(ws + koff) + ((size_t)(bl * H + hh) * 128 + (rb >> 5)) * 2048 + (size_t)(fq * 64 + (rb & 31)) * 8;
+                            *(u32x4*)dst = w0; *(u32x4*)(dst + 32 * 8) = w1;
                         } else {
-                            dst = isk ? (bf16_t*)(ws + OFF_IK) + (size_t)tl * 64 : (bf16_t*)(ws + OFF_IQ) + ((size_t)(bl * 8 + hh) * S + s) * 64;
-                        }
-                        const bool kfrag = kind == 0 && isk;
-#pragma unroll
-                        for (int m = 0; m < 4; ++m) {
-                            u32x2 w; w[0] = cvt_pk_bf16(v[m * 4], v[m * 4 + 1]); w[1] = cvt_pk_bf16(v[m * 4 + 2], v[m * 4 + 3]);
-                            if (kfrag) *(u32x2*)(dst + (m * 64 + (fq >> 1) * 32) * 8 + (fq & 1) * 4) = w;
-                            else *(u32x2*)(dst + m * 16 + fq * 4) = w;
+                            bf16_t* dst;
+                            if (kind == 0) dst = (bf16_t*)(ws + qoff) + ((size_t)(bl * H + hh) * S + rb) * 64;
+                            else dst = isk ? (bf16_t*)(ws + OFF_IK) + (size_t)tl * 64 : (bf16_t*)(ws + OFF_IQ) + ((size_t)(bl * 8 + hh) * S + s) * 64;
+                            *(u32x4*)(dst + fq * 16) = w0; *(u32x4*)(dst + fq * 16 + 8) = w1;
                         }
                     } else if (kind == 1) {
                         const int k5 = rb & 31;
-                        bf16_t* dst = (bf16_t*)(ws + voff) + ((size_t)(bl * H + hh) * 128 + (rb >> 5)) * 2048 + ((k5 >> 4) * 64 + ((k5 >> 2) & 1) * 32) * 8 + ((k5 >> 3) & 1) * 4 + (k5 & 3);
-#pragma unroll
-                        for (int m = 0; m < 4; ++m)
-#pragma unroll
-                            for (int j = 0; j < 4; ++j) dst[((m >> 1) * 128 + (m & 1) * 16 + fq * 4 + j) * 8] = f2bf(v[m * 4 + j]);
+                        bf16_t* dst = (bf16_t*)(ws + voff) + ((size_t)(bl * H + hh) * 128 + (rb >> 5)) * 2048 + ((k5 >> 4) * 64 + ((k5 >> 2) & 1) * 32) * 8 + ((k5 >> 3) & 1) * 4 + (k5 & 3)
+                                      + ((fq >> 1) * 128 + (fq & 1) * 16) * 8;
+#pragma unroll
+                        for (int i = 0; i < 16; ++i) dst[i * 8] = f2bf(v[i]);
                     } else if (kind == 3 || kind == 4) {
-                        bf16_t* dst = kind == 3 ? (bf16_t*)(ws + OFF_SZ) + (size_t)tl * 1536 + (hg - 129) * 64 : (bf16_t*)(ws + OFF_SG) + (size_t)tl * 3072 + (hg - 153) * 64;
-#pragma unroll
-                        for (int i = 0; i < 16; ++i) { const float sg = 1.0f / (1.0f + __expf(-v[i])); v[i] = kind == 3 ? v[i] * sg : sg; }
-#pragma unroll
-                        for (int m = 0; m < 4; ++m) {
-                            u32x2 w; w[0] = cvt_pk_bf16(v[m * 4], v[m * 4 + 1]); w[1] = cvt_pk_bf16(v[m * 4 + 2], v[m * 4 + 3]);
-                            *(u32x2*)(dst + m * 16 + fq * 4) = w;
-                        }
+                        bf16_t* dst = (kind == 3 ? (bf16_t*)(ws + OFF_SZ) + (size_t)tl * 1536 + (hg - 129) * 64 : (bf16_t*)(ws + OFF_SG) + (size_t)tl * 3072 + (hg - 153) * 64) + fq * 16;
+#pragma unroll
+                        for (int i = 0; i < 16; ++i) { const float sg = __builtin_amdgcn_rcpf(1.0f + __expf(-v[i])); v[i] = kind == 3 ? v[i] * sg : sg; }
+                        u32x4 w0, w1;
+#pragma unroll
+                        for (int i = 0; i < 4; ++i) { w0[i] = cvt_pk_bf16(v[2 * i], v[2 * i + 1]); w1[i] = cvt_pk_bf16(v[8 + 2 * i], v[8 + 2 * i + 1]); }
+                        *(u32x4*)dst = w0; *(u32x4*)(dst + 8) = w1;
                     } else if (kind == 5) {
-                        if (fq < 2) { f32x4 o = {v[0], v[1], v[2], v[3]}; *(f32x4*)((float*)(ws + OFF_IW) + (size_t)tl * 8 + fq * 4) = o; }
+                        if (fq == 0) { f32x4 o0 = {v[0], v[1], v[2], v[3]}, o1 = {v[4], v[5], v[6], v[7]}; float* d = (float*)(ws + OFF_IW) + (size_t)tl * 8; *(f32x4*)d = o0; *(f32x4*)(d + 4) = o1; }
                     }
                 }
             }
@@ -374,7 +389,7 @@
                 for (int ai = 0; ai < 2; ++ai)
 #pragma unroll
                     for (int m = 0; m < 4; ++m) {
-                        const int e = brow + ai * 128 + wr * 64 + m * 16 + fq * 4;
+                        const int e = brow + ai * 128 + wr * 64 + fq * 16 + m * 4;
                         const u32x2 gw = *(const u32x2*)(sg + (size_t)tl * 3072 + sub * 1024 + e);
                         f32x4 g4 = {__uint_as_float(gw[0] << 16), __uint_as_float(gw[0] & 0xffff0000u), __uint_as_float(gw[1] << 16), __uint_as_float(gw[1] & 0xffff0000u)};
                         f32x4 r = acc[ai][bj][m][n] * g4;
@@ -406,7 +421,7 @@
                 for (int ai = 0; ai < 2; ++ai)
 #pragma unroll
                     for (int m = 0; m < 4; ++m) {
-                        const int e = brow + ai * 128 + wr * 64 + m * 16 + fq * 4;
+                        const int e = brow + ai * 128 + wr * 64 + fq * 16 + m * 4;
                         f32x4 r = *(const f32x4*)(xin + tg * DM + e) + acc[ai][bj][m][n];
                         if (st) *(f32x4*)(p->out + tg * DM + e) = r;
                     }
@@ -545,12 +560,13 @@
     }
 }
 
-struct AttnAcc { f32x16 o0, o1; float nb, l; };
+struct AttnAcc { f32x16 o0, o1; float nb, l; bool shifted; };
 DI void attn_init(AttnAcc& a, float nb) {
     float z = 0.f; asm volatile("" : "+v"(z));
 #pragma unroll
     for (int i = 0; i < 16; ++i) { a.o0[i] = z; a.o1[i] = z; }
-    a.nb = nb + z; a.l = z;
+    a.shifted = __ballot(nb > 90.f) != 0ull;
+    a.nb = a.shifted ? nb + z : z; a.l = z;
 }
 DI float attn_bound(const bf16x8 (&qf)[4], const float* gk) {
     float qs = 0.f;
@@ -574,10 +590,15 @@
 }
 DI void attn_step(AttnAcc& a, const KVFrag& f, const bf16x8 (&qf)[4], unsigned vm) {
     f32x16 st;
-#pragma unroll
-    for (int i = 0; i < 16; ++i) st[i] = -a.nb;
-#pragma unroll
-    for (int kk = 0; kk < 4; ++kk) st = MFMA32(f.k[kk], qf[kk], st);
+    if (a.shifted) {
+#pragma unroll
+        for (int i = 0; i < 16; ++i) st[i] = -a.nb;
+        st = MFMA32(f.k[0], qf[0], st);
+    } else {
+        st = MFMA32(f.k[0], qf[0], ((f32x16){0.f, 0.f, 0.f, 0.f, 0.f, 0.f, 0.f, 0.f, 0.f, 0.f, 0.f, 0.f, 0.f, 0.f, 0.f, 0.f}));
+    }
+#pragma unroll
+    for (int kk = 1; kk < 4; ++kk) st = MFMA32(f.k[kk], qf[kk], st);
     float pv[16];
 #pragma unroll
     for (int i = 0; i < 16; ++i) pv[i] = fexp2(st[i]);
@@ -612,19 +633,21 @@
     AttnAcc a; attn_init(a, attn_bound(qf, p.qk_g + ((size_t)(layer * 3 + 0) * 2 + 1) * 64));
     const int kfirst = m0 >= 128 ? 0 : (128 - m0) / 32;
     const int tile0 = (rr * n + m0 - 128) / 32 + 0;
-    KVFrag f; kv_load(f, K + (size_t)(tile0 + kfirst) * 2048, Vt + (size_t)(tile0 + kfirst) * 2048, lane);
-    for (int k = kfirst; k < 5; ++k) {
-        KVFrag fn; const int kn = k + 1 < 5 ? k + 1 : k;
-        kv_load(fn, K + (size_t)(tile0 + kn) * 2048, Vt + (size_t)(tile0 + kn) * 2048, lane);
-        const int mk0 = m0 - 128 + 32 * k;
-        unsigned vm = 0xffffu;
-        if (k == 0 || k == 4) {
-            vm = 0;
-#pragma unroll
-            for (int i = 0; i < 16; ++i) { const int d = (m0 + r) - (mk0 + koff(i, h)); if (d >= 0 && d <= 128) vm |= 1u << i; }
-        }
-        attn_step(a, f, qf, vm);
-        f = fn;
+    auto amask = [&](int k) -> unsigned {
+        if (k != 0 && k != 4) return 0xffffu;
+        const int mk0 = m0 - 128 + 32 * k; unsigned vm = 0;
+#pragma unroll
+        for (int i = 0; i < 16; ++i) { const int d = (m0 + r) - (mk0 + koff(i, h)); if (d >= 0 && d <= 128) vm |= 1u << i; }
+        return vm;
+    };
+    KVFrag f0, f1; kv_load(f0, K + (size_t)(tile0 + kfirst) * 2048, Vt + (size_t)(tile0 + kfirst) * 2048, lane);
+    for (int k = kfirst; k < 5; k += 2) {
+        { const int kn = k + 1 < 5 ? k + 1 : k; kv_load(f1, K + (size_t)(tile0 + kn) * 2048, Vt + (size_t)(tile0 + kn) * 2048, lane); }
+        attn_step(a, f0, qf, amask(k));
+        if (k + 1 < 5) {
+            { const int kn = k + 2 < 5 ? k + 2 : k + 1; kv_load(f0, K + (size_t)(tile0 + kn) * 2048, Vt + (size_t)(tile0 + kn) * 2048, lane); }
+            attn_step(a, f1, qf, amask(k + 1));
+        }
     }
     const float l = a.l + shx(a.l, 32);
     const float inv = 1.0f / l;
@@ -659,7 +682,7 @@
     }
 }
 
-DI void attn_b_item(const Params& p, int layer, int bl, int hd, int qb, bool st) {
+DI void attn_b_item(const Params& p, int layer, int bl, int hd, int qb, bool st, int var) {
     char* ws = p.ws;
     const int lane = ltid() & 63, w = ltid() >> 6, r = lane & 31, h = lane >> 5;
     const int q0 = qb * 256 + w * 32;
@@ -670,16 +693,22 @@
     bf16x8 qf[4]; load_q(qf, Q + (size_t)(q0 + r) * 64, h);
     AttnAcc a; attn_init(a, attn_bound(qf, p.qk_g + ((size_t)(layer * 3 + 1) * 2 + 1) * 64));
     const int nkt = q0 / 32 + 1;
-    KVFrag f; kv_load(f, K, Vt, lane);
-    unsigned mw = mrow[0];
-    for (int kt = 0; kt < nkt; ++kt) {
-        KVFrag fn; unsigned mwn = 0;
-        const int ktn = kt + 1 < nkt ? kt + 1 : kt;
-        kv_load(fn, K + (size_t)ktn * 2048, Vt + (size_t)ktn * 2048, lane); mwn = mrow[ktn];
+    auto bmask = [&](unsigned mw) -> unsigned {
         const unsigned ws4 = mw >> (4 * h);
-        const unsigned vm = (ws4 & 0xfu) | ((ws4 >> 4) & 0xf0u) | ((ws4 >> 8) & 0xf00u) | ((ws4 >> 12) & 0xf000u);
-        attn_step(a, f, qf, vm);
-        f = fn; mw = mwn;
+        return (ws4 & 0xfu) | ((ws4 >> 4) & 0xf0u) | ((ws4 >> 8) & 0xf00u) | ((ws4 >> 12) & 0xf000u);
+    };
+    KVFrag f0, f1; kv_load(f0, K, Vt, lane);
+    unsigned mw0 = mrow[0], mw1 = 0;
+    const int tmul = var == 1 ? 0 : 1;
+    for (int kt = 0; kt < nkt; kt += 2) {
+        { const int kn = (kt + 1 < nkt ? kt + 1 : kt) * tmul; kv_load(f1, K + (size_t)kn * 2048, Vt + (size_t)kn * 2048, lane); mw1 = mrow[kn]; }
+        if (var == 2) a.l += __int_as_float((int)f0.k[0][0] + (int)f0.k[3][7] + (int)f0.v[0][0][0] + (int)f0.v[1][1][7] + (int)mw0); else
+        attn_step(a, f0, qf, bmask(mw0));
+        if (kt + 1 < nkt) {
+            { const int kn = (kt + 2 < nkt ? kt + 2 : kt + 1) * tmul; kv_load(f0, K + (size_t)kn * 2048, Vt + (size_t)kn * 2048, lane); mw0 = mrow[kn]; }
+            if (var == 2) a.l += __int_as_float((int)f1.k[0][0] + (int)f1.k[3][7] + (int)f1.v[0][0][0] + (int)f1.v[1][1][7] + (int)mw1); else
+            attn_step(a, f1, qf, bmask(mw1));
+        }
     }
     attn_store_gated(p, a, (size_t)bl * S + q0 + r, 512 + hd * 64, h, st);
 }
@@ -725,24 +754,29 @@
     unsigned vis = 0;
     for (int nb = 0; nb < own; ++nb) if (__ballot((sel >> nb) & 1u) != 0ull) vis |= 1u << nb;
     const int ndiag = q0 / 32;
-    int cb = vis ? __builtin_ctz(vis) : own, ct = cb * 8;
-    unsigned rem = vis ? (vis & (vis - 1)) : 0u;
-    KVFrag f; kv_load(f, K + (size_t)ct * 2048, Vt + (size_t)ct * 2048, lane);
-    while (true) {
-        int nb2 = cb, nt2 = ct + 1; unsigned rem2 = rem; bool last = false;
-        if (cb < own) { if ((nt2 & 7) == 0) { if (rem2) { nb2 = __builtin_ctz(rem2); rem2 &= rem2 - 1; } else nb2 = own; nt2 = nb2 * 8; } }
-        else if (nt2 > ndiag) { last = true; nt2 = ct; }
-        KVFrag fn; kv_load(fn, K + (size_t)nt2 * 2048, Vt + (size_t)nt2 * 2048, lane);
-        unsigned vm;
-        if (cb < own) vm = ((sel >> cb) & 1u) ? 0xffffu : 0u;
-        else if (ct == ndiag) {
-            vm = 0;
-#pragma unroll
-            for (int i = 0; i < 16; ++i) if (koff(i, h) <= r) vm |= 1u << i;
-        } else vm = 0xffffu;
-        attn_step(a, f, qf, vm);
-        if (last) break;
-        f = fn; cb = nb2; ct = nt2; rem = rem2;
+    unsigned long long tm0 = 0ull, tm1 = 0ull;
+    for (int nb = 0; nb < own; ++nb) if ((vis >> nb) & 1u) { if (nb < 8) tm0 |= 0xffull << (8 * nb); else tm1 |= 0xffull << (8 * (nb - 8)); }
+    for (int t = own * 8; t <= ndiag; ++t) { if (t < 64) tm0 |= 1ull << t; else tm1 |= 1ull << (t - 64); }
+    int ntl = __builtin_popcountll(tm0) + __builtin_popcountll(tm1);
+    auto pop = [&]() -> int { int t; if (tm0) { t = __builtin_ctzll(tm0); tm0 &= tm0 - 1; } else if (tm1) { t = 64 + __builtin_ctzll(tm1); tm1 &= tm1 - 1; } else t = ndiag; return t; };
+    auto cmask = [&](int t) -> unsigned {
+        const int cb = t >> 3;
+        if (cb < own) return ((sel >> cb) & 1u) ? 0xffffu : 0u;
+        if (t != ndiag) return 0xffffu;
+        unsigned vm = 0;
+#pragma unroll
+        for (int i = 0; i < 16; ++i) if (koff(i, h) <= r) vm |= 1u << i;
+        return vm;
+    };
+    KVFrag f0, f1; int t0 = pop(), t1 = 0;
+    kv_load(f0, K + (size_t)t0 * 2048, Vt + (size_t)t0 * 2048, lane);
+    for (int it = 0; it < ntl; it += 2) {
+        t1 = pop(); kv_load(f1, K + (size_t)t1 * 2048, Vt + (size_t)t1 * 2048, lane);
+        attn_step(a, f0, qf, cmask(t0));
+        if (it + 1 < ntl) {
+            t0 = pop(); kv_load(f0, K + (size_t)t0 * 2048, Vt + (size_t)t0 * 2048, lane);
+            attn_step(a, f1, qf, cmask(t1));
+        }
     }
     attn_store_gated(p, a, (size_t)bl * S + q0 + r, 1024 + hd * 64, h, st);
 }
@@ -842,6 +876,139 @@
         __syncthreads();
     }
     attn_store_gated(p, a, (size_t)bl * S + q0 + r, (typ ? 1024 : 512) + hd * 64, h, st);
+}
+
+template <int TYP>
+DI void attn_step2(AttnAcc& a0, AttnAcc& a1, KVFrag& f, const bf16x8 (&qa)[4], const bf16x8 (&qb)[4], unsigned vm0, unsigned vm1, bool shifted, const bf16_t* Kn, const bf16_t* Vn, int lane) {
+    f32x16 s0, s1;
+    if (shifted) {
+#pragma unroll
+        for (int i = 0; i < 16; ++i) { s0[i] = -a0.nb; s1[i] = -a1.nb; }
+        s0 = MFMA32(f.k[0], qa[0], s0); s1 = MFMA32(f.k[0], qb[0], s1);
+    } else {
+        const f32x16 z = {0.f, 0.f, 0.f, 0.f, 0.f, 0.f, 0.f, 0.f, 0.f, 0.f, 0.f, 0.f, 0.f, 0.f, 0.f, 0.f};
+        s0 = MFMA32(f.k[0], qa[0], z); s1 = MFMA32(f.k[0], qb[0], z);
+    }
+#pragma unroll
+    for (int kk = 1; kk < 4; ++kk) { s0 = MFMA32(f.k[kk], qa[kk], s0); s1 = MFMA32(f.k[kk], qb[kk], s1); }
+#pragma unroll
+    for (int kk = 0; kk < 4; ++kk) f.k[kk] = *(const bf16x8*)(Kn + (kk * 64 + lane) * 8);
+    float p0[16], p1[16];
+#pragma unroll
+    for (int i = 0; i < 16; ++i) { p0[i] = fexp2(s0[i]); p1[i] = fexp2(s1[i]); }
+    if (TYP == 0 || __ballot((vm0 & vm1) != 0xffffu) != 0ull) {
+#pragma unroll
+        for (int i = 0; i < 16; ++i) {
+            p0[i] = __int_as_float(__float_as_int(p0[i]) & __builtin_amdgcn_sbfe((int)vm0, i, 1));
+            p1[i] = __int_as_float(__float_as_int(p1[i]) & __builtin_amdgcn_sbfe((int)vm1, i, 1));
+        }
+    }
+    a0.l += ((p0[0] + p0[1]) + (p0[2] + p0[3])) + ((p0[4] + p0[5]) + (p0[6] + p0[7])) + (((p0[8] + p0[9]) + (p0[10] + p0[11])) + ((p0[12] + p0[13]) + (p0[14] + p0[15])));
+    a1.l += ((p1[0] + p1[1]) + (p1[2] + p1[3])) + ((p1[4] + p1[5]) + (p1[6] + p1[7])) + (((p1[8] + p1[9]) + (p1[10] + p1[11])) + ((p1[12] + p1[13]) + (p1[14] + p1[15])));
+    u32x4 w00, w01, w10, w11;
+#pragma unroll
+    for (int i = 0; i < 4; ++i) {
+        w00[i] = cvt_pk_bf16(p0[2 * i], p0[2 * i + 1]); w01[i] = cvt_pk_bf16(p0[8 + 2 * i], p0[8 + 2 * i + 1]);
+        w10[i] = cvt_pk_bf16(p1[2 * i], p1[2 * i + 1]); w11[i] = cvt_pk_bf16(p1[8 + 2 * i], p1[8 + 2 * i + 1]);
+    }
+    const bf16x8 f00 = __builtin_bit_cast(bf16x8, w00), f01 = __builtin_bit_cast(bf16x8, w01), f10 = __builtin_bit_cast(bf16x8, w10), f11 = __builtin_bit_cast(bf16x8, w11);
+    a0.o0 = MFMA32(f.v[0][0], f00, a0.o0); a1.o0 = MFMA32(f.v[0][0], f10, a1.o0);
+    a0.o0 = MFMA32(f.v[0][1], f01, a0.o0); a1.o0 = MFMA32(f.v[0][1], f11, a1.o0);
+    a0.o1 = MFMA32(f.v[1][0], f00, a0.o1); a1.o1 = MFMA32(f.v[1][0], f10, a1.o1);
+    a0.o1 = MFMA32(f.v[1][1], f01, a0.o1); a1.o1 = MFMA32(f.v[1][1], f11, a1.o1);
+#pragma unroll
+    for (int db = 0; db < 2; ++db)
+#pragma unroll
+        for (int u = 0; u < 2; ++u) f.v[db][u] = *(const bf16x8*)(Vn + ((db * 2 + u) * 64 + lane) * 8);
+}
+template <int TYP>
+DI void attn_bc2_item(const Params& p, int layer, int bl, int hd, int qp, bool st) {
+    char* ws = p.ws;
+    const int lane = ltid() & 63, w = ltid() >> 6, r = lane & 31, h = lane >> 5;
+    const int own = qp * 2 + (w >> 2), q0 = own * 256 + (w & 3) * 64;
+    const bf16_t* Q = (const bf16_t*)(ws + (TYP ? OFF_QC : OFF_QB)) + (size_t)(bl * 8 + hd) * S * 64;
+    const bf16_t* K = (const bf16_t*)(ws + (TYP ? OFF_KC : OFF_KB)) + (size_t)(bl * 8 + hd) * S * 64;
+    const bf16_t* Vt = (const bf16_t*)(ws + (TYP ? OFF_VC : OFF_VB)) + (size_t)(bl * 8 + hd) * 64 * S;
+    const unsigned* mrow0 = (const unsigned*)(ws + OFF_MASK) + ((size_t)bl * S + q0 + r) * 128;
+    const unsigned* mrow1 = mrow0 + 32 * 128;
+    bf16x8 qa[4], qb[4];
+    load_q(qa, Q + (size_t)(q0 + r) * 64, h); load_q(qb, Q + (size_t)(q0 + 32 + r) * 64, h);
+    const float* gk = p.qk_g + ((size_t)(layer * 3 + 1 + TYP) * 2 + 1) * 64;
+    AttnAcc a0, a1; attn_init(a0, attn_bound(qa, gk)); attn_init(a1, attn_bound(qb, gk));
+    const bool shifted = a0.shifted || a1.shifted;
+    if (shifted && !a0.shifted) a0.nb = 0.f;
+    if (shifted && !a1.shifted) a1.nb = 0.f;
+    const int d0 = q0 / 32, d1 = d0 + 1;
+    unsigned sel0 = 0, sel1 = 0;
+    unsigned long long tm0 = 0ull, tm1 = 0ull;
+    if (TYP == 1) {
+        if (own > 0) {
+            const bf16_t* km = (const bf16_t*)(ws + OFF_KM) + (((size_t)(bl * 8 + hd) * 16 + (r & 15)) * 2) * 64;
+            f32x16 g0, g1;
+#pragma unroll
+            for (int i = 0; i < 16; ++i) { g0[i] = 0.f; g1[i] = 0.f; }
+#pragma unroll
+            for (int kk = 0; kk < 4; ++kk) {
+                bf16x8 ahi = *(const bf16x8*)(km + kk * 16 + h * 8), alo = *(const bf16x8*)(km + 64 + kk * 16 + h * 8);
+                if (r >= 16) { ahi = (bf16x8){0, 0, 0, 0, 0, 0, 0, 0}; alo = ahi; }
+                g0 = MFMA32(ahi, qa[kk], g0); g0 = MFMA32(alo, qa[kk], g0);
+                g1 = MFMA32(ahi, qb[kk], g1); g1 = MFMA32(alo, qb[kk], g1);
+            }
+            auto top3 = [&](const f32x16& gt) -> unsigned {
+                float gl[16];
+#pragma unroll
+                for (int i = 0; i < 8; ++i) {
+                    const float mine = gt[i], oth = shx(mine, 32);
+                    gl[8 * (i >> 2) + (i & 3)] = h == 0 ? mine : oth;
+                    gl[8 * (i >> 2) + 4 + (i & 3)] = h == 0 ? oth : mine;
+                }
+                unsigned sel = 0;
+#pragma unroll
+                for (int pick = 0; pick < 3; ++pick) {
+                    float best = -3.0e38f; int bi = -1;
+#pragma unroll
+                    for (int nb = 0; nb < 16; ++nb) { const bool ok = nb < own && !((sel >> nb) & 1u); if (ok && gl[nb] > best) { best = gl[nb]; bi = nb; } }
+                    if (bi >= 0) sel |= 1u << bi;
+                }
+                return sel;
+            };
+            sel0 = top3(g0); sel1 = top3(g1);
+        }
+        for (int nb = 0; nb < own; ++nb) if (__ballot(((sel0 | sel1) >> nb) & 1u) != 0ull) { if (nb < 8) tm0 |= 0xffull << (8 * nb); else tm1 |= 0xffull << (8 * (nb - 8)); }
+        for (int t = own * 8; t <= d1; ++t) { if (t < 64) tm0 |= 1ull << t; else tm1 |= 1ull << (t - 64); }
+    } else {
+        for (int t = 0; t <= d1; ++t) { if (t < 64) tm0 |= 1ull << t; else tm1 |= 1ull << (t - 64); }
+    }
+    const int ntl = __builtin_popcountll(tm0) + __builtin_popcountll(tm1);
+    auto pop = [&]() -> int { int t; if (tm0) { t = __builtin_ctzll(tm0); tm0 &= tm0 - 1; } else if (tm1) { t = 64 + __builtin_ctzll(tm1); tm1 &= tm1 - 1; } else t = d1; return t; };
+    auto cmask = [&](int t, unsigned sel, int dg) -> unsigned {
+        const int cb = t >> 3;
+        if (cb < own) return ((sel >> cb) & 1u) ? 0xffffu : 0u;
+        if (t < dg) return 0xffffu;
+        if (t > dg) return 0u;
+        unsigned vm = 0;
+#pragma unroll
+        for (int i = 0; i < 16; ++i) if (koff(i, h) <= r) vm |= 1u << i;
+        return vm;
+    };
+    auto bmask = [&](unsigned mw) -> unsigned {
+        const unsigned ws4 = mw >> (4 * h);
+        return (ws4 & 0xfu) | ((ws4 >> 4) & 0xf0u) | ((ws4 >> 8) & 0xf00u) | ((ws4 >> 12) & 0xf000u);
+    };
+    KVFrag f; int tc = pop(), tn = 0;
+    kv_load(f, K + (size_t)tc * 2048, Vt + (size_t)tc * 2048, lane);
+    unsigned mwa = 0, mwb = 0, mwan = 0, mwbn = 0;
+    if (TYP == 0) { mwa = mrow0[tc]; mwb = mrow1[tc]; }
+    for (int it = 0; it < ntl; ++it) {
+        tn = pop();
+        if (TYP == 0) { mwan = mrow0[tn]; mwbn = mrow1[tn]; }
+        unsigned vm0, vm1;
+        if (TYP == 0) { vm0 = bmask(mwa); vm1 = bmask(mwb); } else { vm0 = cmask(tc, sel0, d0); vm1 = cmask(tc, sel1, d1); }
+        attn_step2<TYP>(a0, a1, f, qa, qb, vm0, vm1, shifted, K + (size_t)tn * 2048, Vt + (size_t)tn * 2048, lane);
+        tc = tn; mwa = mwan; mwb = mwbn;
+    }
+    attn_store_gated(p, a0, (size_t)bl * S + q0 + r, (TYP ? 1024 : 512) + hd * 64, h, st);
+    attn_store_gated(p, a1, (size_t)bl * S + q0 + 32 + r, (TYP ? 1024 : 512) + hd * 64, h, st);
 }
 
 DI void merge_a_item(const Params& p, int item, bool st) {
@@ -883,7 +1050,7 @@
     unsigned bartarget = 0;
     if (bid == 0 && threadIdx.x == 0) __hip_atomic_store(barcnt, 0u, __ATOMIC_RELAXED, __HIP_MEMORY_SCOPE_AGENT);
     phase_prep(p, shm_raw);
-    if (p.dupmask & 64) { __syncthreads(); phase_prep(p, shm_raw); }
+    if (DUPMASK & 64) { __syncthreads(); phase_prep(p, shm_raw); }
     grid.sync();
 
 #define LAUNDER() do { } while (0)
@@ -891,14 +1058,14 @@
         for (int grp = 0; grp < NGRP; ++grp) {
             const int gtok0 = grp * TG;
             LAUNDER();
-            for (int rep = 0; rep <= (p.dupmask & 1); ++rep) {
+            for (int rep = 0; rep <= (DUPMASK & 1); ++rep) {
                 EpiIn epi{&p, layer, gtok0};
                 gemm_phase<true>((const bf16_t*)(ws + OFF_WTIN), DM, 0, NPAD, (const bf16_t*)(ws + OFF_XB), DM, 0, TG, DM, 1, epi, shm_g);
             }
             grid_barrier(barcnt, bartarget, (unsigned)G);
-            if (p.dupmask & 32) grid_barrier(barcnt, bartarget, (unsigned)G);
+            if (DUPMASK & 32) grid_barrier(barcnt, bartarget, (unsigned)G);
             LAUNDER();
-            for (int rep = 0; rep <= ((p.dupmask >> 1) & 1); ++rep) {
+            for (int rep = 0; rep <= ((DUPMASK >> 1) & 1); ++rep) {
                 const int nsel = BG * 256;
                 for (int rnd = 0;; ++rnd) {
                     const int it = snake_item(rnd, G, bid);
@@ -909,10 +1076,21 @@
                 for (int it = bid; it < BG * 8 * 16; it += G) kmean_item(p, it / 128, (it / 16) & 7, it & 15, shm_raw);
             }
             grid_barrier(barcnt, bartarget, (unsigned)G);
-            if (p.dupmask & 32) grid_barrier(barcnt, bartarget, (unsigned)G);
+            if (DUPMASK & 32) grid_barrier(barcnt, bartarget, (unsigned)G);
             LAUNDER();
-            for (int rep = ((p.dupmask >> 2) & 1); rep >= 0; --rep) {
-                const bool st = rep == 0;
+            for (int rep = ((DUPMASK >> 2) & 1); rep >= 0; --rep) {
+                const bool st = rep == 0 || p.dupmask == 0x7fffffff;
+#if ATTN64
+                const int nbc = 2 * BG * 8 * 8;
+                for (int rnd = 0;; ++rnd) {
+                    const int it = snake_item(rnd, G, bid);
+                    if (rnd * G >= nbc) break;
+                    if (it < nbc) {
+                        const int qp = 7 - it / (2 * BG * 8), sub = it % (2 * BG * 8), typ = sub / (BG * 8), bl = (sub / 8) % BG, hd = sub & 7;
+                        if (typ == 0) attn_bc2_item<0>(p, layer, bl, hd, qp, st); else attn_bc2_item<1>(p, layer, bl, hd, qp, st);
+                    }
+                }
+#else
                 const int nbc = 2 * BG * 8 * 16;
                 for (int rnd = 0;; ++rnd) {
                     const int it = snake_item(rnd, G, bid);
@@ -923,25 +1101,26 @@
 #if ATTN_LDS
                             attn_bc_item(p, layer, typ, bl, hd, qb, st, shm_raw);
 #else
-                            if (typ == 0) attn_b_item(p, layer, bl, hd, qb, st); else attn_c_item(p, layer, bl, hd, qb, st);
+                            if (typ == 0) attn_b_item(p, layer, bl, hd, qb, st, st ? 0 : ((p.dupmask >> 8) & 3)); else if (st || ((p.dupmask >> 10) & 1) == 0) attn_c_item(p, layer, bl, hd, qb, st);
 #endif
                         }
                     }
                 }
+#endif
                 for (int it = bid; it < TG / 64; it += G) merge_a_item(p, it, st);
             }
             grid_barrier(barcnt, bartarget, (unsigned)G);
-            if (p.dupmask & 32) grid_barrier(barcnt, bartarget, (unsigned)G);
+            if (DUPMASK & 32) grid_barrier(barcnt, bartarget, (unsigned)G);
             LAUNDER();
-            for (int rep = 0; rep <= ((p.dupmask >> 3) & 1); ++rep) {
+            for (int rep = 0; rep <= ((DUPMASK >> 3) & 1); ++rep) {
                 EpiBr epi{&p};
                 gemm_phase<false>((const bf16_t*)(ws + OFF_WTBR) + (size_t)layer * 3 * DM * 512, 512, (size_t)DM * 512, DM, (const bf16_t*)(ws + OFF_SZ), 1536, 512, TG, 512, 3, epi, shm_g);
             }
             grid_barrier(barcnt, bartarget, (unsigned)G);
-            if (p.dupmask & 32) grid_barrier(barcnt, bartarget, (unsigned)G);
+            if (DUPMASK & 32) grid_barrier(barcnt, bartarget, (unsigned)G);
             LAUNDER();
-            for (int rep = ((p.dupmask >> 4) & 1); rep >= 0; --rep) {
-                EpiOut epi{&p, layer, gtok0, rep == 0};
+            for (int rep = ((DUPMASK >> 4) & 1); rep >= 0; --rep) {
+                EpiOut epi{&p, layer, gtok0, rep == 0 || p.dupmask == 0x7fffffff};
                 gemm_phase<false>((const bf16_t*)(ws + OFF_WTOUT) + (size_t)layer * DM * DM, DM, 0, DM, (const bf16_t*)(ws + OFF_MB), DM, 0, TG, DM, 1, epi, shm_g);
                 if (rep == 0) {
                     const int nl = grp + 1 < NGRP ? layer : layer + 1, ng = grp + 1 < NGRP ? grp + 1 : 0;
@@ -955,7 +1134,7 @@
                 }
             }
             grid_barrier(barcnt, bartarget, (unsigned)G);
-            if (p.dupmask & 32) grid_barrier(barcnt, bartarget, (unsigned)G);
+            if (DUPMASK & 32) grid_barrier(barcnt, bartarget, (unsigned)G);
         }
     }
 }
@@ -971,9 +1150,6 @@
         grid_blocks = cus * per_cu;
     }
     if (ws_size < WS_NEED) { fprintf(stderr, "workspace too small: %zu < %zu\n", ws_size, (size_t)WS_NEED); return; }
-#ifndef DUPMASK
-#define DUPMASK 0
-#endif
     Params p{};
     p.dupmask = DUPMASK; p.pad_ = 0;
     p.x = (const float*)d_in[0]; p.pos = (const int*)d_in[1]; p.norm_g = (const float*)d_in[2]; p.w_in = (const float*)d_in[3];
```

Result: faster. 5.818 ms (-2.4%).
